# Kernel tuning notes

Hardware: AMD Instinct MI355X
Metric: run time of the kernel (lower is better)

## Reference

```python
"""Hybrid decoder trunk: two layers of parallel head-group token mixing (Hymba style) plus a squared-ReLU MLP.

Each layer:
  h   = RMSNorm(x)
  P   = h @ w_in      single combined input projection; its columns are partitioned into
        [conv B | conv C | conv h | ret q | ret k | ret v | ret gate | mla c_q | mla c_kv | mla k_rope]
  A   = B * dwconv3(C * h_conv)                       short gated causal convolution, 256 channels
  Rt  = swish(g) * GroupRMS(chunkwise retention)      4 heads, per-head decay gamma_h
  M   = multi-head latent attention (low-rank q / kv, decoupled rotary key, QK-norm), 8 heads
  x   = x + concat(A, Rt, M) @ w_out                  single output projection
  x   = x + relu(RMSNorm(x) @ w_mlp_in)^2 @ w_mlp_out
16 learned meta tokens are prepended before layer 1 (positions 0..15) and dropped at the end.

Inputs:  x (BATCH, SEQ, D_MODEL) float32 and per-layer parameters stacked on a leading DEPTH axis.
Output:  (BATCH, SEQ, D_MODEL).
"""
import math
import jax, jax.numpy as jnp
from jax import lax

D_MODEL = 1024
BATCH = 32
SEQ = 2048
DEPTH = 2

N_META = 16
CHUNK = 128
Q_BLOCK = 128
CONV_W = 256
CONV_K = 3
RET_HEADS = 4
RET_DK = 64
RET_DV = 64
MLA_HEADS = 8
MLA_NOPE = 64
MLA_ROPE = 32
MLA_V = 64
MLA_QK = MLA_NOPE + MLA_ROPE
Q_LORA = 256
KV_LORA = 128
MIX_OUT = CONV_W + RET_HEADS * RET_DV + MLA_HEADS * MLA_V
D_FF = 4 * D_MODEL
ROPE_BASE = 10000.0
NORM_EPS = 1e-6
IN_SIZES = (CONV_W, CONV_W, CONV_W,
            RET_HEADS * RET_DK, RET_HEADS * RET_DK, RET_HEADS * RET_DV, RET_HEADS * RET_DV,
            Q_LORA, KV_LORA, MLA_ROPE)
D_IN = sum(IN_SIZES)


def rms_norm(x, g):
    xf = x.astype(jnp.float32)
    y = xf * lax.rsqrt(jnp.mean(jnp.square(xf), axis=-1, keepdims=True) + NORM_EPS)
    return (y * g.astype(jnp.float32)).astype(x.dtype)


def rope_tables(n_pos, dim, dtype):
    inv = 1.0 / (ROPE_BASE ** (jnp.arange(0, dim, 2, dtype=jnp.float32) / dim))
    ang = jnp.arange(n_pos, dtype=jnp.float32)[:, None] * inv[None, :]
    return jnp.cos(ang).astype(dtype), jnp.sin(ang).astype(dtype)


def apply_rope(x, cos, sin):
    x1, x2 = jnp.split(x, 2, axis=-1)
    c = cos[None, :, None, :]
    s = sin[None, :, None, :]
    return jnp.concatenate([x1 * c - x2 * s, x2 * c + x1 * s], axis=-1)


def causal_dwconv(u, w):
    return lax.conv_general_dilated(
        u, w[:, None, :].astype(u.dtype), window_strides=(1,), padding=[(CONV_K - 1, 0)],
        dimension_numbers=('NWC', 'WIO', 'NWC'), feature_group_count=u.shape[-1])


def chunkwise_retention(q, k, v):
    B, T, H, dk = q.shape
    dv = v.shape[-1]
    pad = CHUNK - N_META
    f32 = jnp.float32
    padw = ((0, 0), (pad, 0), (0, 0), (0, 0))
    qp = jnp.pad(q.astype(f32), padw)
    kp = jnp.pad(k.astype(f32), padw)
    vp = jnp.pad(v.astype(f32), padw)
    n = (T + pad) // CHUNK

    def to_chunks(a):
        return a.reshape(B, n, CHUNK, H, a.shape[-1]).transpose(1, 0, 3, 2, 4)

    log_g = jnp.log1p(-jnp.exp2(-5.0 - jnp.arange(H, dtype=f32)))
    idx = jnp.arange(CHUNK, dtype=f32)
    diff = idx[:, None] - idx[None, :]
    decay = jnp.where(diff >= 0, jnp.exp(jnp.maximum(diff, 0.0)[None] * log_g[:, None, None]), 0.0)
    xi = jnp.exp((idx[None, :] + 1.0) * log_g[:, None])[..., None]
    zeta = jnp.exp((CHUNK - 1.0 - idx[None, :]) * log_g[:, None])[..., None]
    chunk_decay = jnp.exp(CHUNK * log_g)[:, None, None]

    def step(state, xs):
        qc, kc, vc = xs
        scores = jnp.einsum('bhid,bhjd->bhij', qc, kc) * decay
        inner = jnp.einsum('bhij,bhje->bhie', scores, vc)
        cross = jnp.einsum('bhid,bhde->bhie', qc, state) * xi
        new_state = chunk_decay * state + jnp.einsum('bhjd,bhje->bhde', kc * zeta, vc)
        return new_state, inner + cross

    state0 = jnp.zeros((B, H, dk, dv), f32)
    _, out = lax.scan(step, state0, (to_chunks(qp), to_chunks(kp), to_chunks(vp)))
    out = out.transpose(1, 0, 3, 2, 4).reshape(B, n * CHUNK, H, dv)[:, pad:]
    return out.astype(q.dtype)


def block_causal_attention(q, k, v):
    T = q.shape[1]
    scale = 1.0 / math.sqrt(q.shape[-1])
    bounds = [(0, N_META)] + [(s, min(s + Q_BLOCK, T)) for s in range(N_META, T, Q_BLOCK)]
    outs = []
    for s, e in bounds:
        qb, kb, vb = q[:, s:e], k[:, :e], v[:, :e]
        logits = jnp.einsum('bqhd,bkhd->bhqk', qb, kb).astype(jnp.float32) * scale
        mask = jnp.arange(e)[None, :] <= jnp.arange(s, e)[:, None]
        p = jax.nn.softmax(jnp.where(mask, logits, -jnp.inf), axis=-1).astype(vb.dtype)
        outs.append(jnp.einsum('bhqk,bkhd->bqhd', p, vb))
    return jnp.concatenate(outs, axis=1)


def hybrid_layer(x, cos_r, sin_r, cos_m, sin_m, attn_norm_g, w_in, conv_w, ret_gn_g,
                 q_norm_g, w_uq, kv_norm_g, w_ukv, q_head_norm_g, k_head_norm_g, w_out,
                 mlp_norm_g, w_mlp_in, w_mlp_out):
    B, T, _ = x.shape
    h = rms_norm(x, attn_norm_g)
    proj = h @ w_in
    offs = []
    acc = 0
    for sz in IN_SIZES[:-1]:
        acc += sz
        offs.append(acc)
    cb, cc, ch, rq, rk, rv, rg, cq, ckv, kr = jnp.split(proj, offs, axis=-1)

    y_conv = cb * causal_dwconv(cc * ch, conv_w)

    q_r = apply_rope(rq.reshape(B, T, RET_HEADS, RET_DK), cos_r, sin_r)
    k_r = apply_rope(rk.reshape(B, T, RET_HEADS, RET_DK), cos_r, sin_r) * (RET_DK ** -0.5)
    v_r = rv.reshape(B, T, RET_HEADS, RET_DV)
    o_r = rms_norm(chunkwise_retention(q_r, k_r, v_r), ret_gn_g)
    y_ret = jax.nn.silu(rg) * o_r.reshape(B, T, RET_HEADS * RET_DV)

    q_m = (rms_norm(cq, q_norm_g) @ w_uq).reshape(B, T, MLA_HEADS, MLA_QK)
    kv = (rms_norm(ckv, kv_norm_g) @ w_ukv).reshape(B, T, MLA_HEADS, MLA_NOPE + MLA_V)
    k_nope, v_m = kv[..., :MLA_NOPE], kv[..., MLA_NOPE:]
    k_rope = jnp.broadcast_to(kr[:, :, None, :], (B, T, MLA_HEADS, MLA_ROPE))
    k_m = jnp.concatenate([k_nope, k_rope], axis=-1)
    q_m = rms_norm(q_m, q_head_norm_g)
    k_m = rms_norm(k_m, k_head_norm_g)
    q_m = jnp.concatenate([q_m[..., :MLA_NOPE], apply_rope(q_m[..., MLA_NOPE:], cos_m, sin_m)], axis=-1)
    k_m = jnp.concatenate([k_m[..., :MLA_NOPE], apply_rope(k_m[..., MLA_NOPE:], cos_m, sin_m)], axis=-1)
    y_mla = block_causal_attention(q_m, k_m, v_m).reshape(B, T, MLA_HEADS * MLA_V)

    x = x + jnp.concatenate([y_conv, y_ret, y_mla], axis=-1) @ w_out

    u = rms_norm(x, mlp_norm_g) @ w_mlp_in
    return x + jnp.square(jax.nn.relu(u)) @ w_mlp_out


def setup_inputs(seed: int = 0) -> dict:
    key = jax.random.key(seed)
    ks = jax.random.split(key, 16)
    nrm = jax.random.normal

    def gain(k, shape):
        return 1.0 + 0.02 * nrm(k, shape, jnp.float32)

    return {
        "x": nrm(ks[0], (BATCH, SEQ, D_MODEL), jnp.float32),
        "meta_tokens": nrm(ks[1], (N_META, D_MODEL), jnp.float32),
        "attn_norm_g": gain(ks[2], (DEPTH, D_MODEL)),
        "w_in": nrm(ks[3], (DEPTH, D_MODEL, D_IN), jnp.float32) * D_MODEL ** -0.5,
        "conv_w": nrm(ks[4], (DEPTH, CONV_K, CONV_W), jnp.float32) * CONV_K ** -0.5,
        "ret_gn_g": gain(ks[5], (DEPTH, RET_HEADS, RET_DV)),
        "q_norm_g": gain(ks[6], (DEPTH, Q_LORA)),
        "w_uq": nrm(ks[7], (DEPTH, Q_LORA, MLA_HEADS * MLA_QK), jnp.float32) * Q_LORA ** -0.5,
        "kv_norm_g": gain(ks[8], (DEPTH, KV_LORA)),
        "w_ukv": nrm(ks[9], (DEPTH, KV_LORA, MLA_HEADS * (MLA_NOPE + MLA_V)), jnp.float32) * KV_LORA ** -0.5,
        "q_head_norm_g": gain(ks[10], (DEPTH, MLA_QK)),
        "k_head_norm_g": gain(ks[11], (DEPTH, MLA_QK)),
        "w_out": nrm(ks[12], (DEPTH, MIX_OUT, D_MODEL), jnp.float32) * MIX_OUT ** -0.5,
        "mlp_norm_g": gain(ks[13], (DEPTH, D_MODEL)),
        "w_mlp_in": nrm(ks[14], (DEPTH, D_MODEL, D_FF), jnp.float32) * D_MODEL ** -0.5,
        "w_mlp_out": nrm(ks[15], (DEPTH, D_FF, D_MODEL), jnp.float32) * D_FF ** -0.5,
    }


def reference(x, meta_tokens, attn_norm_g, w_in, conv_w, ret_gn_g, q_norm_g, w_uq, kv_norm_g,
              w_ukv, q_head_norm_g, k_head_norm_g, w_out, mlp_norm_g, w_mlp_in, w_mlp_out):
    B = x.shape[0]
    meta = jnp.broadcast_to(meta_tokens.astype(x.dtype)[None], (B, N_META, D_MODEL))
    h = jnp.concatenate([meta, x], axis=1)
    T = h.shape[1]
    cos_r, sin_r = rope_tables(T, RET_DK, h.dtype)
    cos_m, sin_m = rope_tables(T, MLA_ROPE, h.dtype)
    for l in range(DEPTH):
        h = hybrid_layer(h, cos_r, sin_r, cos_m, sin_m, attn_norm_g[l], w_in[l], conv_w[l],
                         ret_gn_g[l], q_norm_g[l], w_uq[l], kv_norm_g[l], w_ukv[l],
                         q_head_norm_g[l], k_head_norm_g[l], w_out[l], mlp_norm_g[l],
                         w_mlp_in[l], w_mlp_out[l])
    return h[:, N_META:]
```

## Files before the change

### kernel.hip

```cpp
#include <hip/hip_runtime.h>
#include <hip/hip_cooperative_groups.h>
#include <cstdio>
#include <cstdint>
#include <cmath>
namespace cg = cooperative_groups;
#ifndef MK_MULTI
#define MK_MULTI 0
#endif
namespace pg8 {
#define PG8_LAS __attribute__((address_space(3)))
typedef unsigned short bf16_t;
typedef short bf16x8 __attribute__((ext_vector_type(8)));
typedef float f32x4 __attribute__((ext_vector_type(4)));
typedef unsigned u32x4 __attribute__((ext_vector_type(4)));
typedef unsigned u32x2 __attribute__((ext_vector_type(2)));
constexpr int BM = 256, BK = 64, HALF = 128, HTB = HALF * BK * 2  , STAGE_BYTES = 8 * HTB, NXCD = 8, WGM = 8;

__host__ __device__ __forceinline__ int lds_byte(int r, int c) { const int st = (r >> 4) * 2 + (c >> 5), rr = r & 15, cc = c & 31, ob = rr * 64 + cc * 2; return st * 1024 + (ob ^ (((ob >> 9) & 1) << 5)); }
__host__ __device__ __forceinline__ void stage_rc(int b, int& R, int& C) { const int st = b / 1024, sb = b % 1024, swz = sb ^ (((sb >> 9) & 1) << 5); R = (st >> 1) * 16 + swz / 64; C = (st & 1) * 32 + (swz % 64) / 2; }
__host__ __device__ __forceinline__ int perm32(int rho) { const int n = rho >> 4, i = rho & 15; return 8 * (i >> 2) + 4 * n + (i & 3); }

__device__ __forceinline__ int opaque_tid() { int t = threadIdx.x; asm volatile("" : "+v"(t)); return t; }
struct Unit { int pm, pn; };
struct Gemm { const bf16_t* A; const bf16_t* Bt; int M, N, K, lda; };

struct StaticOrder {
    int nM, nN, nwg, G, c;
    __host__ __device__ void init(int M, int N, int G_, int c_) { nM = M / BM; nN = N / BM; nwg = nM * nN; G = G_; c = c_; }
    __host__ __device__ bool next(int i, Unit& u) const {
        const long L = (long)i * G + c; if (L >= nwg) return false;
        int wgid = (int)L; { const int q = nwg / NXCD, r = nwg % NXCD, xcd = wgid % NXCD, off = wgid / NXCD; wgid = (xcd < r ? xcd * (q + 1) : r * (q + 1) + (xcd - r) * q) + off; }
        const int nig = WGM * nN, gid = wgid / nig, fm = gid * WGM, gsz = (nM - fm) < WGM ? (nM - fm) : WGM;
        u.pm = fm + ((wgid % nig) % gsz); u.pn = (wgid % nig) / gsz; return true;
    }
    __device__ __forceinline__ void a_ready(const Unit&) const {}
    __device__ __forceinline__ void done(const Unit&) const {}
};

__device__ __forceinline__ unsigned cvt_pk_bf16(float lo, float hi) { unsigned r; asm volatile("v_cvt_pk_bf16_f32 %0, %1, %2" : "=v"(r) : "v"(lo), "v"(hi)); return r; }
struct EpiAny {
    static constexpr bool AFTER_DRAIN = false;
    int mode, perm; bf16_t* O; int ldc; bf16_t* xr; float* out; float* ssx; const float* rs_src; float* ssq; float* sskv;
    __device__ __forceinline__ void operator()(const f32x4 (&acc)[2][2][4][2], const Unit& u, int wr, int wc, int fr, int fq) const {
        if (mode < 2) {
            const int row0 = u.pm * BM + wr * 64 + fr; const int col0 = u.pn * BM + wc * 32 + 8 * fq; const bool sq = mode == 1;
            const int sstile = ssq ? (u.pn == 7 ? 1 : (u.pn == 8 ? 2 : 0)) : 0;
#pragma unroll
            for (int ai = 0; ai < 2; ++ai)
#pragma unroll
                for (int m = 0; m < 4; ++m) { const int row = row0 + ai * HALF + m * 16; bf16_t* rowp = O + (size_t)row * ldc + col0;
                    float rs = 1.f;
                    if (rs_src) { const f32x4* p = (const f32x4*)(rs_src + (size_t)row * 16); const f32x4 a = (p[0] + p[1]) + (p[2] + p[3]); rs = 1.0f / sqrtf(((a[0] + a[1]) + (a[2] + a[3])) * (1.f / 1024.f) + 1e-6f); }
                    float part = 0.f;
#pragma unroll
                    for (int bj = 0; bj < 2; ++bj) { f32x4 v0 = acc[ai][bj][m][0] * rs, v1 = acc[ai][bj][m][1] * rs;
                        if (sq) {
#pragma unroll
                            for (int e = 0; e < 4; ++e) { const float a = fmaxf(v0[e], 0.f), b = fmaxf(v1[e], 0.f); v0[e] = a * a; v1[e] = b * b; } }
                        if (sstile == 1 || (sstile == 2 && bj == 0)) part += ((v0[0] * v0[0] + v0[1] * v0[1]) + (v0[2] * v0[2] + v0[3] * v0[3])) + ((v1[0] * v1[0] + v1[1] * v1[1]) + (v1[2] * v1[2] + v1[3] * v1[3]));
                        u32x4 w; w.x = cvt_pk_bf16(v0[0], v0[1]); w.y = cvt_pk_bf16(v0[2], v0[3]); w.z = cvt_pk_bf16(v1[0], v1[1]); w.w = cvt_pk_bf16(v1[2], v1[3]);
                        *(u32x4*)(rowp + bj * HALF) = w; }
                    if (sstile) { part += __shfl_xor(part, 16); part += __shfl_xor(part, 32); if (fq == 0) (sstile == 1 ? ssq : sskv)[(size_t)row * 4 + wc] = part; }
                }
        } else {
            const int col0 = u.pn * BM + wc * 32 + 4 * fq; const bool toout = mode == 3;
#pragma unroll
            for (int ai = 0; ai < 2; ++ai)
#pragma unroll
                for (int m = 0; m < 4; ++m) { const int r = u.pm * BM + ai * HALF + wr * 64 + m * 16 + fr; bf16_t* xp = xr + (size_t)r * 1024 + col0; float* op = out + (size_t)r * 1024 + col0; float part = 0.f;
#pragma unroll
                    for (int bj = 0; bj < 2; ++bj)
#pragma unroll
                        for (int n = 0; n < 2; ++n) { const u32x2 xw = *(const u32x2*)(xp + bj * HALF + n * 16);
                            f32x4 v = acc[ai][bj][m][n]; v[0] += __uint_as_float(xw.x << 16); v[1] += __uint_as_float(xw.x & 0xffff0000u); v[2] += __uint_as_float(xw.y << 16); v[3] += __uint_as_float(xw.y & 0xffff0000u);
                            if (toout) *(f32x4*)(op + bj * HALF + n * 16) = v;
                            else { part += (v[0] * v[0] + v[1] * v[1]) + (v[2] * v[2] + v[3] * v[3]); u32x2 w; w.x = cvt_pk_bf16(v[0], v[1]); w.y = cvt_pk_bf16(v[2], v[3]); *(u32x2*)(xp + bj * HALF + n * 16) = w; } }
                    if (!toout) { part += __shfl_xor(part, 16); part += __shfl_xor(part, 32); if (fq == 0) ssx[(size_t)r * 16 + u.pn * 4 + wc] = part; }
                    asm volatile("" ::: "memory"); }
        }
    }
};

template <class Epi, class Sched, bool ALIGN_EPI = false, bool SP2 = false>
__device__ __forceinline__ void gemm_phase(PG8_LAS unsigned char* lds, const Gemm g, const Sched& S, const Epi& E, const int tid_in) {
    int tid_o = tid_in; asm volatile("" : "+v"(tid_o));
    const int tid = tid_o, wid = __builtin_amdgcn_readfirstlane(tid >> 6), lane = tid & 63, wr = wid >> 2, wc = wid & 3, fr = lane & 15, fq = lane >> 4;
    const int K = g.K, nt = K / BK;
    unsigned voffA[2], voffB[2];
#pragma unroll
    for (int i = 0; i < 2; ++i) { int R, C; stage_rc(tid * 16 + i * 8192, R, C); const int Rb = E.perm ? ((R & ~31) + perm32(R & 31)) : R;
        voffA[i] = (unsigned)(R * g.lda + C) * 2u; voffB[i] = (unsigned)(Rb * K + C) * 2u; }
    const size_t kstep = (size_t)(BK * 2);
    const size_t hstepA = (size_t)HALF * g.lda * 2, hstepB = (size_t)HALF * K * 2;
    const size_t tstepA = 2 * hstepA, tstepB = 2 * hstepB;
    const unsigned ldsw = (unsigned)wid * 1024u;
    const int aoff = lds_byte(wr * 64 + fr, fq * 8), boff = lds_byte(wc * 32 + fr, fq * 8);
#define PG8_SA(b, h) (((b) * 2 + (h)) * HTB)
#define PG8_SB(b, h) ((4 + (b) * 2 + (h)) * HTB)
#define PG8_STAGE(bufoff, gbase, voff) do { _Pragma("unroll") for (int _i = 0; _i < 2; ++_i) \
        __builtin_amdgcn_global_load_lds((const unsigned*)((const char*)(gbase) + (voff)[_i]), (PG8_LAS unsigned*)(lds + (bufoff) + ldsw + _i * 8192), 16, 0, 0); } while (0)
#define PG8_LDA(dst, b, h) do { _Pragma("unroll") for (int m = 0; m < 4; ++m) _Pragma("unroll") for (int k = 0; k < 2; ++k) dst[m][k] = *(const PG8_LAS bf16x8*)(lds + PG8_SA(b, h) + aoff + m * 2048 + k * 1024); } while (0)
#define PG8_LDB(dst, b, h) do { _Pragma("unroll") for (int n = 0; n < 2; ++n) _Pragma("unroll") for (int k = 0; k < 2; ++k) dst[n][k] = *(const PG8_LAS bf16x8*)(lds + PG8_SB(b, h) + boff + n * 2048 + k * 1024); } while (0)
#define PG8_MMA(ai, bj, At, Bt) do { __builtin_amdgcn_s_setprio(1); _Pragma("unroll") for (int m = 0; m < 4; ++m) _Pragma("unroll") for (int n = 0; n < 2; ++n) _Pragma("unroll") for (int k = 0; k < 2; ++k) \
        acc[ai][bj][m][n] = __builtin_amdgcn_mfma_f32_16x16x32_bf16(Bt[n][k], At[m][k], acc[ai][bj][m][n], 0, 0, 0); __builtin_amdgcn_s_setprio(0); } while (0)
#define PG8_WAIT_V(n) asm volatile("s_waitcnt vmcnt(" #n ")" ::: "memory")
#define PG8_WAIT_L(n) asm volatile("s_waitcnt lgkmcnt(" #n ")" ::: "memory")
#define PG8_BAR __builtin_amdgcn_s_barrier()
#define PG8_SCHED __builtin_amdgcn_sched_barrier(0)
    Unit cur, nxt; int ui = 0;
    if (!S.next(0, cur)) return;
    f32x4 acc[2][2][4][2];
#pragma unroll
    for (int a = 0; a < 2; ++a)
#pragma unroll
        for (int b = 0; b < 2; ++b)
#pragma unroll
            for (int m = 0; m < 4; ++m)
#pragma unroll
                for (int n = 0; n < 2; ++n) acc[a][b][m][n] = (f32x4){0.f, 0.f, 0.f, 0.f};
    bf16x8 At[4][2], B0[2][2], B1[2][2];
    const char* cA = (const char*)g.A + (size_t)cur.pm * tstepA; const char* cB = (const char*)g.Bt + (size_t)cur.pn * tstepB;
    S.a_ready(cur);
    if constexpr (SP2) {
        PG8_STAGE(PG8_SB(0, 0), cB, voffB); PG8_STAGE(PG8_SB(0, 1), cB + hstepB, voffB); PG8_STAGE(PG8_SA(0, 0), cA, voffA); PG8_STAGE(PG8_SA(0, 1), cA + hstepA, voffA);
        if (wr == 1) PG8_BAR;
        PG8_WAIT_V(2); PG8_BAR;
        PG8_STAGE(PG8_SB(1, 0), cB + kstep, voffB); PG8_STAGE(PG8_SA(1, 0), cA + kstep, voffA); PG8_STAGE(PG8_SB(1, 1), cB + hstepB + kstep, voffB);
        PG8_WAIT_V(6); PG8_BAR;
    } else {
        PG8_STAGE(PG8_SB(0, 0), cB, voffB); PG8_STAGE(PG8_SA(0, 0), cA, voffA); PG8_STAGE(PG8_SB(0, 1), cB + hstepB, voffB); PG8_STAGE(PG8_SA(0, 1), cA + hstepA, voffA);
        if (wr == 1) PG8_BAR;
        PG8_WAIT_V(4); PG8_BAR;
        PG8_STAGE(PG8_SB(1, 0), cB + kstep, voffB); PG8_STAGE(PG8_SA(1, 0), cA + kstep, voffA); PG8_STAGE(PG8_SB(1, 1), cB + hstepB + kstep, voffB);
        PG8_WAIT_V(6); PG8_BAR;
    }
    for (;;) {
        const bool has_next = S.next(ui + 1, nxt);
        const char* nA = has_next ? (const char*)g.A + (size_t)nxt.pm * tstepA : cA; const char* nB = has_next ? (const char*)g.Bt + (size_t)nxt.pn * tstepB : cB;
        for (int t = 0; t < nt; t += 2) {
            const bool last = (t == nt - 2);
            const char* a1 = cA + (size_t)(t + 1) * kstep;
            const char* a2 = last ? nA : cA + (size_t)(t + 2) * kstep; const char* b2 = last ? nB : cB + (size_t)(t + 2) * kstep;
            const char* a3 = a2 + kstep; const char* b3 = b2 + kstep;
            if (last && has_next) S.a_ready(nxt);
            if constexpr (SP2) {
            PG8_LDB(B0, 0, 0); PG8_LDB(B1, 0, 1); PG8_SCHED; PG8_LDA(At, 0, 0); PG8_STAGE(PG8_SA(1, 1), a1 + hstepA, voffA);
            PG8_WAIT_V(8); PG8_WAIT_L(0); PG8_BAR; PG8_MMA(0, 0, At, B0); PG8_MMA(0, 1, At, B1); PG8_BAR; PG8_SCHED;
            PG8_LDA(At, 0, 1); PG8_STAGE(PG8_SB(0, 0), b2, voffB); PG8_STAGE(PG8_SB(0, 1), b2 + hstepB, voffB); PG8_STAGE(PG8_SA(0, 0), a2, voffA);
            PG8_WAIT_V(8); PG8_WAIT_L(0); PG8_BAR; PG8_MMA(1, 0, At, B0); PG8_MMA(1, 1, At, B1); PG8_BAR; PG8_SCHED;
            PG8_LDB(B0, 1, 0); PG8_LDB(B1, 1, 1); PG8_SCHED; PG8_LDA(At, 1, 0); PG8_STAGE(PG8_SA(0, 1), a2 + hstepA, voffA);
            PG8_WAIT_V(8); PG8_WAIT_L(0); PG8_BAR; PG8_MMA(0, 0, At, B0); PG8_MMA(0, 1, At, B1); PG8_BAR; PG8_SCHED;
            PG8_LDA(At, 1, 1); PG8_STAGE(PG8_SB(1, 0), b3, voffB); PG8_STAGE(PG8_SB(1, 1), b3 + hstepB, voffB); PG8_STAGE(PG8_SA(1, 0), a3, voffA);
            PG8_WAIT_V(8); PG8_WAIT_L(0); PG8_BAR; PG8_MMA(1, 0, At, B0); PG8_MMA(1, 1, At, B1); PG8_BAR; PG8_SCHED;
            } else {
            PG8_LDB(B0, 0, 0); PG8_SCHED; PG8_LDA(At, 0, 0); PG8_STAGE(PG8_SA(1, 1), a1 + hstepA, voffA);
            PG8_WAIT_L(8); PG8_BAR; PG8_WAIT_L(0); PG8_MMA(0, 0, At, B0); PG8_BAR; PG8_SCHED;
            PG8_LDB(B1, 0, 1); PG8_STAGE(PG8_SB(0, 0), b2, voffB);
            PG8_BAR; PG8_WAIT_L(0); PG8_MMA(0, 1, At, B1); PG8_BAR;
            PG8_LDA(At, 0, 1); PG8_STAGE(PG8_SA(0, 0), a2, voffA);
            PG8_BAR; PG8_WAIT_L(0); PG8_MMA(1, 0, At, B0); PG8_BAR; PG8_SCHED;
            PG8_STAGE(PG8_SB(0, 1), b2 + hstepB, voffB);
            PG8_WAIT_V(6); PG8_BAR; PG8_MMA(1, 1, At, B1); PG8_BAR;
            PG8_LDB(B0, 1, 0); PG8_SCHED; PG8_LDA(At, 1, 0); PG8_STAGE(PG8_SA(0, 1), a2 + hstepA, voffA);
            PG8_WAIT_L(8); PG8_BAR; PG8_WAIT_L(0); PG8_MMA(0, 0, At, B0); PG8_BAR; PG8_SCHED;
            PG8_LDB(B1, 1, 1); PG8_STAGE(PG8_SB(1, 0), b3, voffB);
            PG8_BAR; PG8_WAIT_L(0); PG8_MMA(0, 1, At, B1); PG8_BAR;
            PG8_LDA(At, 1, 1); PG8_STAGE(PG8_SA(1, 0), a3, voffA);
            PG8_BAR; PG8_WAIT_L(0); PG8_MMA(1, 0, At, B0); PG8_BAR; PG8_SCHED;
            PG8_STAGE(PG8_SB(1, 1), b3 + hstepB, voffB);
            PG8_WAIT_V(6); PG8_BAR; PG8_MMA(1, 1, At, B1); PG8_BAR;
            }
        }
        if constexpr (ALIGN_EPI) { if (wr == 0) PG8_BAR; }
        if constexpr (!Epi::AFTER_DRAIN) { E(acc, cur, wr, wc, fr, fq); S.done(cur); }
        if (!has_next) break;
#pragma unroll
        for (int a = 0; a < 2; ++a)
#pragma unroll
            for (int b = 0; b < 2; ++b)
#pragma unroll
                for (int m = 0; m < 4; ++m)
#pragma unroll
                    for (int n = 0; n < 2; ++n) acc[a][b][m][n] = (f32x4){0.f, 0.f, 0.f, 0.f};
        cur = nxt; cA = nA; cB = nB; ++ui;
        if constexpr (ALIGN_EPI) { if (wr == 1) PG8_BAR; }
    }
    PG8_WAIT_V(0);
    if constexpr (!ALIGN_EPI) { if (wr == 0) PG8_BAR; }
    PG8_BAR;
    if constexpr (Epi::AFTER_DRAIN) { E.fused(acc, cur, wr, wc, fr, fq, lds, wid, lane); S.done(cur); }
#undef PG8_SA
#undef PG8_SB
#undef PG8_STAGE
#undef PG8_LDA
#undef PG8_LDB
#undef PG8_MMA
#undef PG8_WAIT_V
#undef PG8_WAIT_L
#undef PG8_BAR
#undef PG8_SCHED
}
}

#define GAS __attribute__((address_space(1)))
#define LAS __attribute__((address_space(3)))
typedef unsigned short bf16;
typedef unsigned u32x4 __attribute__((ext_vector_type(4)));
typedef unsigned u32x2 __attribute__((ext_vector_type(2)));
typedef float f32x4 __attribute__((ext_vector_type(4)));
typedef float f32x2 __attribute__((ext_vector_type(2)));
typedef short bf16x8 __attribute__((ext_vector_type(8)));
typedef float f32x16 __attribute__((ext_vector_type(16)));
constexpr int DM = 1024, BATCH = 32, SEQ = 2048, NMETA = 16, TT = SEQ + NMETA, DIN = 2208, DINP = 2304, DFF = 4096, DEPTH = 2;
constexpr int MREAL = BATCH * SEQ, MR0 = MREAL, MV = MREAL + NMETA, M = MREAL + 256;
static_assert(MREAL % 256 == 0, "row tiles");
__device__ __forceinline__ int rowof(int b, int t) { return t < NMETA ? MR0 + t : b * SEQ + (t - NMETA); }
constexpr int C_CB = 0, C_CC = 256, C_CH = 512, C_RQ = 768, C_RK = 1024, C_RV = 1280, C_RG = 1536, C_CQ = 1792, C_CKV = 2048, C_KR = 2176;
constexpr float EPS = 1e-6f;
constexpr float QSCALE = 0.10206207261596575f * 1.4426950408889634f;
constexpr size_t MiB = 1u << 20;
constexpr size_t WS_RT = 1 * MiB, WS_MT = 1 * MiB + 768 * 1024;
constexpr size_t WS_WIN = 4 * MiB, WS_WUQ = 13 * MiB, WS_WUKV = 14 * MiB, WS_WOUT = 15 * MiB, WS_W1 = 19 * MiB, WS_W2 = 35 * MiB;
constexpr size_t WS_X = 52 * MiB, WS_XN = 310 * MiB, WS_PROJ = 440 * MiB, WS_QRAW = 731 * MiB, WS_KV = 828 * MiB, WS_H = 440 * MiB, WS_SSX = 958 * MiB, WS_SSQ = 964 * MiB, WS_SSKV = 966 * MiB, WS_END = 968 * MiB;
static_assert(WS_X + (size_t)M * DM * 4 <= WS_XN && WS_XN + (size_t)M * DM * 2 <= WS_PROJ && WS_PROJ + (size_t)M * DINP * 2 <= WS_QRAW && WS_QRAW + (size_t)M * 768 * 2 <= WS_KV &&
              WS_KV + (size_t)M * 1024 * 2 <= WS_SSX && WS_H + (size_t)M * DFF * 2 <= WS_SSX && WS_SSX + (size_t)M * 64 <= WS_SSQ && WS_SSQ + (size_t)M * 16 <= WS_SSKV && WS_SSKV + (size_t)M * 16 <= WS_END, "d_ws map");
constexpr int NWAVES = 8, LDS_BYTES = 147456;

__device__ __forceinline__ unsigned f2bf(float f) { unsigned u = __builtin_bit_cast(unsigned, f); return (u + 0x7fffu + ((u >> 16) & 1u)) >> 16; }
__device__ __forceinline__ unsigned pk2(float lo, float hi) { return f2bf(lo) | (f2bf(hi) << 16); }
__device__ __forceinline__ float bflo(unsigned w) { return __uint_as_float(w << 16); }
__device__ __forceinline__ float bfhi(unsigned w) { return __uint_as_float(w & 0xffff0000u); }
__device__ __forceinline__ float bf1(bf16 h) { return __uint_as_float((unsigned)h << 16); }
__device__ __forceinline__ float wave_sum(float v) {
#pragma unroll
    for (int o = 1; o < 64; o <<= 1) v += __shfl_xor(v, o);
    return v;
}
__device__ __forceinline__ float half_sum(float v) {
#pragma unroll
    for (int o = 1; o < 32; o <<= 1) v += __shfl_xor(v, o);
    return v;
}

namespace att {
typedef float f32x2_t __attribute__((ext_vector_type(2))); typedef __bf16 bf16x2_t __attribute__((ext_vector_type(2)));
__device__ __forceinline__ unsigned cvtpk(float lo, float hi) { f32x2_t v = {lo, hi}; bf16x2_t b = __builtin_convertvector(v, bf16x2_t); return __builtin_bit_cast(unsigned, b); }
constexpr int VP = 144;
__device__ __forceinline__ float xhalf_max(float v) { auto rr = __builtin_amdgcn_permlane32_swap(__float_as_uint(v), __float_as_uint(v), false, false); return fmaxf(__uint_as_float(rr[0]), __uint_as_float(rr[1])); }
__device__ __forceinline__ float xhalf_sum(float v) { auto rr = __builtin_amdgcn_permlane32_swap(__float_as_uint(v), __float_as_uint(v), false, false); return __uint_as_float(rr[0]) + __uint_as_float(rr[1]); }
template <int DQK, bool SM>
__device__ __forceinline__ void unit(LAS unsigned char* lds, const bf16* Q, int ldq, const bf16* K, int ldk, const bf16* V, int ldv, bf16* O, int ldo,
                                     const bf16* G, int ldg, const float* gain, float lg2, int b, int q0, int qend, const int tid_in) {
    constexpr int KP = DQK * 2 + 16, CH = DQK / 8, ND = DQK / 16, KB = 64 * KP, VB = 64 * VP, SB = KB + VB;
    int tid_o = tid_in; asm volatile("" : "+v"(tid_o));
    const int tid = tid_o, lane = tid & 63, wid = __builtin_amdgcn_readfirstlane(tid >> 6), r32 = lane & 31, hi = lane >> 5;
    const int q0w = q0 + 32 * wid, tq = q0w + r32;
    const bool wact = q0w < qend;
    bf16x8 qr[ND];
    const int qrow = rowof(b, tq < TT ? tq : TT - 1);
    { const bf16* qp = Q + (size_t)qrow * ldq + 8 * hi;
#pragma unroll
      for (int d0 = 0; d0 < ND; ++d0) qr[d0] = *(const bf16x8*)(qp + 16 * d0); }
    const int ntiles = (qend - 1) / 64 + 1;
    const int nw = wact ? ((q0w + 31) / 64 + 1 < ntiles ? (q0w + 31) / 64 + 1 : ntiles) : 0;
    const int nfull = (q0w + 1) / 64;
    const int kkey0 = tid / CH, kch0 = tid % CH, kkey1 = (tid + 512) / CH, kch1 = (tid + 512) % CH;
    const bool has2 = (64 * CH > 512) && (tid + 512 < 64 * CH);
    const int vkey = tid & 63, vch = tid >> 6;
    const int pr32 = (r32 & 0x13) | ((r32 & 4) << 1) | ((r32 & 8) >> 1);
    const int koff = pr32 * KP + 16 * hi, voff = KB + r32 * VP + 16 * hi;
    u32x4 kreg0, kreg1 = {0u, 0u, 0u, 0u}, vreg;
#define ATT_LOAD(j) do { int r0_ = 64 * (j) + kkey0; r0_ = r0_ < TT ? r0_ : TT - 1; kreg0 = *(const u32x4*)(K + (size_t)rowof(b, r0_) * ldk + 8 * kch0); \
        if (has2) { int r1_ = 64 * (j) + kkey1; r1_ = r1_ < TT ? r1_ : TT - 1; kreg1 = *(const u32x4*)(K + (size_t)rowof(b, r1_) * ldk + 8 * kch1); } \
        int rv_ = 64 * (j) + vkey; rv_ = rv_ < TT ? rv_ : TT - 1; vreg = *(const u32x4*)(V + (size_t)rowof(b, rv_) * ldv + 8 * vch); } while (0)
#define ATT_STORE(so) do { *(LAS u32x4*)(lds + (so) + kkey0 * KP + 16 * kch0) = kreg0; if (has2) *(LAS u32x4*)(lds + (so) + kkey1 * KP + 16 * kch1) = kreg1; \
        LAS unsigned char* vd_ = lds + (so) + KB + (8 * vch) * VP + 2 * vkey; \
        _Pragma("unroll") for (int i_ = 0; i_ < 8; ++i_) { const unsigned w_ = vreg[i_ >> 1]; *(LAS unsigned short*)(vd_ + i_ * VP) = (unsigned short)((i_ & 1) ? (w_ >> 16) : (w_ & 0xffffu)); } } while (0)
#define ATT_KREAD(so) do { const LAS unsigned char* kb_ = lds + (so) + koff; \
        _Pragma("unroll") for (int d0 = 0; d0 < ND; ++d0) { kf0[d0] = *(const LAS bf16x8*)(kb_ + 32 * d0); kf1[d0] = *(const LAS bf16x8*)(kb_ + 32 * KP + 32 * d0); } } while (0)
#define ATT_VREAD(so) do { const LAS unsigned char* vb_ = lds + (so) + voff; \
        _Pragma("unroll") for (int ks = 0; ks < 4; ++ks) { vf0[ks] = *(const LAS bf16x8*)(vb_ + 32 * ks); vf1[ks] = *(const LAS bf16x8*)(vb_ + 32 * VP + 32 * ks); } } while (0)
#define ATT_QKM(S0, S1) do { \
        _Pragma("unroll") for (int r_ = 0; r_ < 16; ++r_) { S0[r_] = 0.f; S1[r_] = 0.f; } \
        _Pragma("unroll") for (int d0 = 0; d0 < ND; ++d0) { \
            S0 = __builtin_amdgcn_mfma_f32_32x32x16_bf16(kf0[d0], qr[d0], S0, 0, 0, 0); S1 = __builtin_amdgcn_mfma_f32_32x32x16_bf16(kf1[d0], qr[d0], S1, 0, 0, 0); } } while (0)
#define ATT_TILE(j, so, MASK) do { const int kbase_ = 64 * (j) + 8 * hi; \
        if (SM) { \
            if (MASK) { _Pragma("unroll") for (int r = 0; r < 16; ++r) { const int kk = kbase_ + 16 * (r >> 3) + (r & 7); if (kk > tq) s0[r] = -INFINITY; if (kk + 32 > tq) s1[r] = -INFINITY; } } \
            float mx = fmaxf(s0[0], s1[0]); \
            _Pragma("unroll") for (int r = 1; r < 16; ++r) mx = fmaxf(mx, fmaxf(s0[r], s1[r])); \
            mx = xhalf_max(mx); \
            const float mn = fmaxf(m_run, mx), alpha = __builtin_amdgcn_exp2f(m_run - mn); m_run = mn; \
            float ps = 0.f; \
            _Pragma("unroll") for (int r = 0; r < 16; ++r) { s0[r] = __builtin_amdgcn_exp2f(s0[r] - mn); s1[r] = __builtin_amdgcn_exp2f(s1[r] - mn); ps += s0[r] + s1[r]; } \
            l_run = l_run * alpha + ps; \
            _Pragma("unroll") for (int r = 0; r < 16; ++r) { o0[r] *= alpha; o1[r] *= alpha; } \
        } else { \
            const float rf0 = __builtin_amdgcn_exp2f(lg2 * (float)(tq - kbase_)), rf1 = rf0 * c32; \
            _Pragma("unroll") for (int r = 0; r < 16; ++r) { s0[r] = (s0[r] * cfac[r]) * rf0; s1[r] = (s1[r] * cfac[r]) * rf1; } \
            if (MASK) { _Pragma("unroll") for (int r = 0; r < 16; ++r) { const int kk = kbase_ + 16 * (r >> 3) + (r & 7); if (kk > tq) s0[r] = 0.f; if (kk + 32 > tq) s1[r] = 0.f; } } \
        } \
        u32x4 pw[4]; \
        _Pragma("unroll") for (int ks = 0; ks < 2; ++ks) { \
            pw[ks] = (u32x4){cvtpk(s0[8 * ks], s0[8 * ks + 1]), cvtpk(s0[8 * ks + 2], s0[8 * ks + 3]), cvtpk(s0[8 * ks + 4], s0[8 * ks + 5]), cvtpk(s0[8 * ks + 6], s0[8 * ks + 7])}; \
            pw[2 + ks] = (u32x4){cvtpk(s1[8 * ks], s1[8 * ks + 1]), cvtpk(s1[8 * ks + 2], s1[8 * ks + 3]), cvtpk(s1[8 * ks + 4], s1[8 * ks + 5]), cvtpk(s1[8 * ks + 6], s1[8 * ks + 7])}; } \
        _Pragma("unroll") for (int ks = 0; ks < 4; ++ks) { const bf16x8 pf_ = __builtin_bit_cast(bf16x8, pw[ks]); \
            o0 = __builtin_amdgcn_mfma_f32_32x32x16_bf16(vf0[ks], pf_, o0, 0, 0, 0); o1 = __builtin_amdgcn_mfma_f32_32x32x16_bf16(vf1[ks], pf_, o1, 0, 0, 0); } } while (0)
    f32x16 o0, o1, s0, s1, t0, t1; bf16x8 kf0[ND], kf1[ND], vf0[4], vf1[4];
#pragma unroll
    for (int r = 0; r < 16; ++r) { o0[r] = 0.f; o1[r] = 0.f; s0[r] = 0.f; s1[r] = 0.f; t0[r] = 0.f; t1[r] = 0.f; }
    float m_run = -INFINITY, l_run = 0.f;
    float cfac[16]; const float c32 = SM ? 0.f : __builtin_amdgcn_exp2f(-32.f * lg2);
#pragma unroll
    for (int r = 0; r < 16; ++r) cfac[r] = SM ? 0.f : __builtin_amdgcn_exp2f(-lg2 * (float)(16 * (r >> 3) + (r & 7)));
    int so_c = 0, so_n = SB, so_nn = 2 * SB;
    ATT_LOAD(0); ATT_STORE(0);
    if (ntiles > 1) { ATT_LOAD(1); ATT_STORE(SB); }
    __syncthreads();
    if (nw > 0) { ATT_KREAD(0); __builtin_amdgcn_sched_barrier(0); ATT_QKM(s0, s1); }
    for (int j = 0; j < ntiles; ++j) {
        if (j + 2 < ntiles) ATT_LOAD(j + 2);
        if (j + 1 < nw && j < nfull) {
            if (SM || wid < 4) {
                ATT_KREAD(so_n); ATT_VREAD(so_c); __builtin_amdgcn_sched_barrier(0);
                ATT_QKM(t0, t1);
                ATT_TILE(j, so_c, false);
            } else {
                ATT_VREAD(so_c); __builtin_amdgcn_sched_barrier(0);
                ATT_TILE(j, so_c, false); __builtin_amdgcn_sched_barrier(0);
                ATT_KREAD(so_n); __builtin_amdgcn_sched_barrier(0);
                ATT_QKM(t0, t1);
            }
#pragma unroll
            for (int r = 0; r < 16; ++r) { s0[r] = t0[r]; s1[r] = t1[r]; }
        } else if (j < nw) {
            if (j + 1 < nw) { ATT_KREAD(so_n); ATT_VREAD(so_c); __builtin_amdgcn_sched_barrier(0); ATT_QKM(t0, t1); } else { ATT_VREAD(so_c); }
            ATT_TILE(j, so_c, true);
#pragma unroll
            for (int r = 0; r < 16; ++r) { s0[r] = t0[r]; s1[r] = t1[r]; }
        }
        if (j + 2 < ntiles) ATT_STORE(so_nn);
        __syncthreads();
        { const int t_ = so_c; so_c = so_n; so_n = so_nn; so_nn = t_; }
    }
#undef ATT_LOAD
#undef ATT_STORE
#undef ATT_KREAD
#undef ATT_VREAD
#undef ATT_QKM
#undef ATT_TILE
    if (wact) {
        if (SM) {
            const float l = xhalf_sum(l_run), inv = 1.f / l;
            if (tq < qend) { bf16* op = O + (size_t)qrow * ldo + 4 * hi;
#pragma unroll
                for (int g = 0; g < 4; ++g) {
                    u32x2 a, bq; a.x = cvtpk(o0[4 * g] * inv, o0[4 * g + 1] * inv); a.y = cvtpk(o0[4 * g + 2] * inv, o0[4 * g + 3] * inv);
                    bq.x = cvtpk(o1[4 * g] * inv, o1[4 * g + 1] * inv); bq.y = cvtpk(o1[4 * g + 2] * inv, o1[4 * g + 3] * inv);
                    *(u32x2*)(op + 8 * g) = a; *(u32x2*)(op + 32 + 8 * g) = bq; } }
        } else {
            float ss = 0.f;
#pragma unroll
            for (int r = 0; r < 16; ++r) ss += o0[r] * o0[r] + o1[r] * o1[r];
            ss = xhalf_sum(ss);
            const float rs = 1.0f / sqrtf(ss * (1.f / 64.f) + EPS);
            if (tq < qend) { bf16* op = O + (size_t)qrow * ldo + 4 * hi; const bf16* gp = G + (size_t)qrow * ldg + 4 * hi; const float* gn = gain + 4 * hi;
#pragma unroll
                for (int g = 0; g < 4; ++g) {
#pragma unroll
                    for (int db = 0; db < 2; ++db) {
                        const u32x2 gw = *(const u32x2*)(gp + 32 * db + 8 * g); const f32x4 ga = *(const f32x4*)(gn + 32 * db + 8 * g);
                        float gv[4] = {bflo(gw.x), bfhi(gw.x), bflo(gw.y), bfhi(gw.y)}; float y[4];
#pragma unroll
                        for (int e = 0; e < 4; ++e) { const float ov = db ? o1[4 * g + e] : o0[4 * g + e]; const float sg = gv[e] / (1.f + __expf(-gv[e])); y[e] = ov * rs * ga[e] * sg; }
                        u32x2 w; w.x = cvtpk(y[0], y[1]); w.y = cvtpk(y[2], y[3]); *(u32x2*)(op + 32 * db + 8 * g) = w; } } }
        }
    }
}
}

struct Args { const float* in[16]; float* out; unsigned char* ws; int ph_lo, ph_hi; };
typedef const __attribute__((address_space(4))) Args* KArgsP;
#define RT   ((f32x2*)(ws + WS_RT))
#define MT   ((f32x2*)(ws + WS_MT))
#define WIN  ((bf16*)(ws + WS_WIN))
#define WUQ  ((bf16*)(ws + WS_WUQ))
#define WUKV ((bf16*)(ws + WS_WUKV))
#define WOUT ((bf16*)(ws + WS_WOUT))
#define W1   ((bf16*)(ws + WS_W1))
#define W2   ((bf16*)(ws + WS_W2))
#define XR   ((bf16*)(ws + WS_X))
#define XN   ((bf16*)(ws + WS_XN))
#define MIX  ((bf16*)(ws + WS_XN))
#define PROJ ((bf16*)(ws + WS_PROJ))
#define QRAW ((bf16*)(ws + WS_QRAW))
#define KVR  ((bf16*)(ws + WS_KV))
#define HB   ((bf16*)(ws + WS_H))
#define SSX  ((float*)(ws + WS_SSX))
#define SSQ  ((float*)(ws + WS_SSQ))
#define SSKV ((float*)(ws + WS_SSKV))
enum { I_X = 0, I_META, I_ANG, I_WIN, I_CONVW, I_RETG, I_QNG, I_WUQ, I_KVNG, I_WUKV, I_QHG, I_KHG, I_WOUT, I_MLPG, I_W1, I_W2 };
constexpr int NPP = 7, NPHASE = 1 + NPP * DEPTH;

__device__ __forceinline__ void p0_transpose_item(const float* W, const float* gk, int K, int N, bf16* WT, LAS float* scr, int item, int lane) {
    const int nblk = N / 32, kb = item / nblk, nb = item % nblk, k0 = 64 * kb, n0 = 32 * nb;
#pragma unroll 8
    for (int i = 0; i < 32; ++i) { const int kk = 2 * i + (lane >> 5); const float gv = gk ? gk[k0 + kk] : 1.f; scr[kk * 33 + (lane & 31)] = W[(size_t)(k0 + kk) * N + n0 + (lane & 31)] * gv; }
    asm volatile("s_waitcnt lgkmcnt(0)" ::: "memory");
    const int c = lane & 7;
#pragma unroll
    for (int j = 0; j < 4; ++j) { const int n = (lane >> 3) + 8 * j; const LAS float* s = scr + (8 * c) * 33 + n;
        u32x4 o; o.x = pk2(s[0 * 33], s[1 * 33]); o.y = pk2(s[2 * 33], s[3 * 33]); o.z = pk2(s[4 * 33], s[5 * 33]); o.w = pk2(s[6 * 33], s[7 * 33]);
        *(u32x4*)(WT + (size_t)(n0 + n) * K + k0 + 8 * c) = o; }
    asm volatile("s_waitcnt lgkmcnt(0)" ::: "memory");
}
__device__ __forceinline__ void row_prep(const float* xrow, bf16* orow, float* ss16, int lane) {
    const f32x4* xr = (const f32x4*)xrow + lane;
    f32x4 v[4]; float s = 0.f;
#pragma unroll
    for (int j = 0; j < 4; ++j) { v[j] = xr[64 * j]; s += (v[j].x * v[j].x + v[j].y * v[j].y) + (v[j].z * v[j].z + v[j].w * v[j].w); }
    const float tot = wave_sum(s);
    if (lane < 16) ss16[lane] = lane == 0 ? tot : 0.f;
    unsigned long long* o8 = (unsigned long long*)orow + lane;
#pragma unroll
    for (int j = 0; j < 4; ++j) o8[64 * j] = (unsigned long long)att::cvtpk(v[j].x, v[j].y) | ((unsigned long long)att::cvtpk(v[j].z, v[j].w) << 32);
}
__device__ __forceinline__ f32x2 cossin(float ang) {
    const float n = rintf(ang * 0.15915494309189535f);
    float r = fmaf(-n, 6.28125f, ang); r = fmaf(-n, 0.0019353071795864769f, r);
    const float rev = r * 0.15915494309189535f;
    f32x2 o; o.x = __builtin_amdgcn_cosf(rev); o.y = __builtin_amdgcn_sinf(rev); return o;
}

struct EpiMeta { int mode, need_rs; bf16* O; int ldc; bf16* xr; };
__device__ __forceinline__ void meta_gemm(const bf16* A, int lda, const bf16* Bt, int N, int K, const EpiMeta& E, int gw, int NGW, int lane) {
    for (int n = gw; n < N; n += NGW) {
        float acc[16], ssa[16];
#pragma unroll
        for (int r = 0; r < 16; ++r) { acc[r] = 0.f; ssa[r] = 0.f; }
        for (int c = lane; c < K / 8; c += 64) {
            const u32x4 w = *(const u32x4*)(Bt + (size_t)n * K + 8 * c);
            float wf[8];
#pragma unroll
            for (int e = 0; e < 4; ++e) { wf[2 * e] = bflo(w[e]); wf[2 * e + 1] = bfhi(w[e]); }
#pragma unroll
            for (int r = 0; r < 16; ++r) { const u32x4 a = *(const u32x4*)(A + (size_t)r * lda + 8 * c);
#pragma unroll
                for (int e = 0; e < 4; ++e) { const float a0 = bflo(a[e]), a1 = bfhi(a[e]); acc[r] += a0 * wf[2 * e] + a1 * wf[2 * e + 1]; ssa[r] += a0 * a0 + a1 * a1; } }
        }
        float mine = 0.f, myss = 0.f;
#pragma unroll
        for (int r = 0; r < 16; ++r) { const float s = wave_sum(acc[r]), q = E.need_rs ? wave_sum(ssa[r]) : 0.f; if (lane == r) { mine = s; myss = q; } }
        if (lane < 16) { const int r = lane;
            if (E.mode < 2) { float v = mine * (E.need_rs ? 1.0f / sqrtf(myss * (1.f / 1024.f) + EPS) : 1.f); if (E.mode == 1) { v = fmaxf(v, 0.f); v = v * v; } E.O[(size_t)(MR0 + r) * E.ldc + n] = (bf16)f2bf(v); }
            else { bf16* p = E.xr + (size_t)(MR0 + r) * DM + n; *p = (bf16)f2bf(bf1(*p) + mine); } }
    }
}

__global__ void __launch_bounds__(NWAVES * 64, 2) hybrid_fwd(Args args) {
    extern __shared__ __attribute__((aligned(16))) unsigned char lds_raw[];
    LAS unsigned char* lds = (LAS unsigned char*)lds_raw;
    cg::grid_group grid = cg::this_grid();
    const int G = gridDim.x, NGW = G * NWAVES;
    const int wave_s = __builtin_amdgcn_readfirstlane((int)threadIdx.x >> 6);
    const int lo = args.ph_lo, hi = args.ph_hi;
    for (int ph = lo; ph < hi; ++ph) {
        KArgsP ap = (KArgsP)__builtin_amdgcn_kernarg_segment_ptr(); asm volatile("" : "+s"(ap));
        unsigned char* const ws = ap->ws;
        int wave = wave_s; asm volatile("" : "+s"(wave));
        int lane = (int)__builtin_amdgcn_mbcnt_hi(~0u, __builtin_amdgcn_mbcnt_lo(~0u, 0u)); asm volatile("" : "+v"(lane));
        const int tid = wave * 64 + lane, gw = blockIdx.x * NWAVES + wave;
        const int l = ph == 0 ? 0 : (ph - 1) / NPP, k = ph == 0 ? -1 : (ph - 1) % NPP;
        if (k == -1) {
            LAS float* scr = (LAS float*)(lds + wave * 16384);
            constexpr int I_IN = 16 * 69, I_UQ = 4 * 24, I_UKV = 2 * 32, I_O = 16 * 32, I_1 = 16 * 128, I_2 = 64 * 32, I_L = I_IN + I_UQ + I_UKV + I_O + I_1 + I_2;
            for (int it = gw; it < DEPTH * I_L; it += NGW) {
                const int ll = it / I_L; int r = it - ll * I_L;
                if (r < I_IN) { p0_transpose_item(ap->in[I_WIN] + (size_t)ll * DM * DIN, ap->in[I_ANG] + ll * DM, DM, DIN, WIN + (size_t)ll * DINP * DM, scr, r, lane); continue; } r -= I_IN;
                if (r < I_UQ) { p0_transpose_item(ap->in[I_WUQ] + (size_t)ll * 256 * 768, ap->in[I_QNG] + ll * 256, 256, 768, WUQ + (size_t)ll * 768 * 256, scr, r, lane); continue; } r -= I_UQ;
                if (r < I_UKV) { p0_transpose_item(ap->in[I_WUKV] + (size_t)ll * 128 * 1024, ap->in[I_KVNG] + ll * 128, 128, 1024, WUKV + (size_t)ll * 1024 * 128, scr, r, lane); continue; } r -= I_UKV;
                if (r < I_O) { p0_transpose_item(ap->in[I_WOUT] + (size_t)ll * DM * DM, nullptr, DM, DM, WOUT + (size_t)ll * DM * DM, scr, r, lane); continue; } r -= I_O;
                if (r < I_1) { p0_transpose_item(ap->in[I_W1] + (size_t)ll * DM * DFF, ap->in[I_MLPG] + ll * DM, DM, DFF, W1 + (size_t)ll * DFF * DM, scr, r, lane); continue; } r -= I_1;
                p0_transpose_item(ap->in[I_W2] + (size_t)ll * DFF * DM, nullptr, DFF, DM, W2 + (size_t)ll * DM * DFF, scr, r, lane);
            }
            for (int it = gw; it < DEPTH * (DINP - DIN); it += NGW) {
                const int ll = it / (DINP - DIN), r = DIN + it % (DINP - DIN); u32x4* p = (u32x4*)(WIN + ((size_t)ll * DINP + r) * DM) + lane;
                u32x4 z = {0u, 0u, 0u, 0u}; asm volatile("" : "+v"(z));
                p[0] = z; p[64] = z;
            }
            for (int e = blockIdx.x * 512 + tid; e < TT * 32; e += G * 512) { const int t = e >> 5, i = e & 31; const float inv = exp2f(-13.287712379549449f * (float)(2 * i) * (1.f / 64.f)); RT[e] = cossin((float)t * inv); }
            for (int e = blockIdx.x * 512 + tid; e < TT * 16; e += G * 512) { const int t = e >> 4, i = e & 15; const float inv = exp2f(-13.287712379549449f * (float)(2 * i) * (1.f / 32.f)); MT[e] = cossin((float)t * inv); }
            for (int m = gw; m < MV; m += NGW) {
                const float* src = m >= MR0 ? ap->in[I_META] + (size_t)(m - MR0) * DM : ap->in[I_X] + (size_t)m * DM;
                row_prep(src, XR + (size_t)m * DM, SSX + (size_t)m * 16, lane); }
        } else if (k == 0 || k == 1 || k == 4 || k == 5 || k == 6) {
            const int ng = k == 1 ? 2 : 1;
            for (int gi = 0; gi < ng; ++gi) {
                pg8::Gemm g; pg8::EpiAny E; E.xr = XR; E.out = ap->out; E.O = nullptr; E.ldc = 0; E.ssx = SSX; E.rs_src = nullptr; E.ssq = nullptr; E.sskv = nullptr;
                EpiMeta Em; Em.need_rs = 0; Em.O = nullptr; Em.ldc = 0; Em.xr = XR;
                if (k == 0)      { g = pg8::Gemm{XR, WIN + (size_t)l * DINP * DM, MREAL, DINP, DM, DM}; E.mode = 0; E.perm = 1; E.O = PROJ; E.ldc = DINP; E.rs_src = SSX; E.ssq = SSQ; E.sskv = SSKV; Em.need_rs = 1; }
                else if (k == 1 && gi == 0) { g = pg8::Gemm{PROJ + C_CQ, WUQ + (size_t)l * 768 * 256, MREAL, 768, 256, DINP}; E.mode = 0; E.perm = 1; E.O = QRAW; E.ldc = 768; }
                else if (k == 1) { g = pg8::Gemm{PROJ + C_CKV, WUKV + (size_t)l * 1024 * 128, MREAL, 1024, 128, DINP}; E.mode = 0; E.perm = 1; E.O = KVR; E.ldc = 1024; }
                else if (k == 4) { g = pg8::Gemm{MIX, WOUT + (size_t)l * DM * DM, MREAL, DM, DM, DM}; E.mode = 2; E.perm = 0; }
                else if (k == 5) { g = pg8::Gemm{XR, W1 + (size_t)l * DFF * DM, MREAL, DFF, DM, DM}; E.mode = 1; E.perm = 1; E.O = HB; E.ldc = DFF; E.rs_src = SSX; Em.need_rs = 1; }
                else             { g = pg8::Gemm{HB, W2 + (size_t)l * DM * DFF, MREAL, DM, DFF, DFF}; E.mode = (l == DEPTH - 1) ? 3 : 2; E.perm = 0; }
                Em.mode = E.mode; Em.O = E.O; Em.ldc = E.ldc;
                pg8::StaticOrder S; S.init(MREAL, g.N, G, (int)blockIdx.x);
                pg8::gemm_phase<pg8::EpiAny, pg8::StaticOrder, true, true>(lds, g, S, E, tid);
                if (E.mode != 3) meta_gemm(g.A + (size_t)MR0 * g.lda, g.lda, g.Bt, g.N, g.K, Em, gw, NGW, lane);
            }
            if (k == 1) {
                const float* cw = ap->in[I_CONVW] + l * 3 * 256;
                for (int it = blockIdx.x * 512 + tid; it < MV * 32; it += G * 512) {
                    const int m = it >> 5, c = (it & 31) * 8; const int t = m >= MR0 ? m - MR0 : (m & (SEQ - 1)) + NMETA; const bf16* pr = PROJ + (size_t)m * DINP;
                    const u32x4 cbv = *(const u32x4*)(pr + C_CB + c); float a[8];
#pragma unroll
                    for (int e = 0; e < 8; ++e) a[e] = 0.f;
#pragma unroll
                    for (int j = 0; j < 3; ++j) { const int tj = t - 2 + j; if (tj >= 0) { const int mj = (m >= MR0 || tj >= NMETA) ? m - (2 - j) : MR0 + tj;
                            const bf16* p2 = PROJ + (size_t)mj * DINP; const u32x4 ccv = *(const u32x4*)(p2 + C_CC + c), chv = *(const u32x4*)(p2 + C_CH + c);
                            const f32x4 w0 = *(const f32x4*)(cw + j * 256 + c), w1 = *(const f32x4*)(cw + j * 256 + c + 4);
#pragma unroll
                            for (int e = 0; e < 4; ++e) { const float wl = e < 2 ? w0[2 * e] : w1[2 * e - 4], wh = e < 2 ? w0[2 * e + 1] : w1[2 * e - 3];
                                a[2 * e] += wl * (bflo(ccv[e]) * bflo(chv[e])); a[2 * e + 1] += wh * (bfhi(ccv[e]) * bfhi(chv[e])); } } }
                    u32x4 o;
#pragma unroll
                    for (int e = 0; e < 4; ++e) o[e] = att::cvtpk(bflo(cbv[e]) * a[2 * e], bfhi(cbv[e]) * a[2 * e + 1]);
                    *(u32x4*)(MIX + (size_t)m * DM + c) = o;
                }
                for (int it = blockIdx.x * 512 + tid; it < MV * 32; it += G * 512) {
                    const int m = it >> 5, j = it & 31, w = j >> 4, h = (j >> 2) & 3, i0 = (j & 3) * 8; const int t = m >= MR0 ? m - MR0 : (m & (SEQ - 1)) + NMETA;
                    bf16* p = PROJ + (size_t)m * DINP + (w ? C_RK : C_RQ) + 64 * h + i0; const float sc = w ? 0.125f : 1.f;
                    const u32x4 x1 = *(const u32x4*)p, x2 = *(const u32x4*)(p + 32); const f32x4* cs = (const f32x4*)(RT + t * 32 + i0);
                    u32x4 o1, o2;
#pragma unroll
                    for (int e = 0; e < 4; ++e) { const f32x4 c4 = cs[e]; const float a0 = bflo(x1[e]), a1 = bfhi(x1[e]), b0 = bflo(x2[e]), b1 = bfhi(x2[e]);
                        o1[e] = att::cvtpk((a0 * c4.x - b0 * c4.y) * sc, (a1 * c4.z - b1 * c4.w) * sc); o2[e] = att::cvtpk((b0 * c4.x + a0 * c4.y) * sc, (b1 * c4.z + a1 * c4.w) * sc); }
                    *(u32x4*)p = o1; *(u32x4*)(p + 32) = o2;
                }
            }
        } else if (k == 2) {
            const float* qg = ap->in[I_QHG] + l * 96; const float* kg = ap->in[I_KHG] + l * 96;
            for (int it = blockIdx.x * 512 + tid; it < MV * 8; it += G * 512) {
                const int m = it >> 3, h = it & 7; const int t = m >= MR0 ? m - MR0 : (m & (SEQ - 1)) + NMETA;
                float sumq, sumkv;
                if (m < MR0) { const f32x4 sq4 = *(const f32x4*)(SSQ + (size_t)m * 4), sk4 = *(const f32x4*)(SSKV + (size_t)m * 4); sumq = (sq4.x + sq4.y) + (sq4.z + sq4.w); sumkv = (sk4.x + sk4.y) + (sk4.z + sk4.w); }
                else { sumq = 0.f; sumkv = 0.f; const bf16* pc = PROJ + (size_t)m * DINP + C_CQ;
                    for (int c = 0; c < 48; ++c) { const u32x4 v = *(const u32x4*)(pc + 8 * c); float s = 0.f;
#pragma unroll
                        for (int e = 0; e < 4; ++e) { const float a0 = bflo(v[e]), a1 = bfhi(v[e]); s += a0 * a0 + a1 * a1; }
                        if (c < 32) sumq += s; else sumkv += s; } }
                const float s_q = 1.0f / sqrtf(sumq * (1.f / 256.f) + EPS), s_kv = 1.0f / sqrtf(sumkv * (1.f / 128.f) + EPS);
                const f32x4* mt = (const f32x4*)(MT + t * 16);
                { bf16* q = QRAW + (size_t)m * 768 + 96 * h; u32x4 w[12]; float ss = 0.f;
#pragma unroll
                  for (int c = 0; c < 12; ++c) w[c] = *(const u32x4*)(q + 8 * c);
#pragma unroll
                  for (int c = 0; c < 12; ++c)
#pragma unroll
                      for (int e = 0; e < 4; ++e) { const float a0 = bflo(w[c][e]), a1 = bfhi(w[c][e]); ss += a0 * a0 + a1 * a1; }
                  const float rs = s_q * QSCALE / sqrtf(s_q * s_q * ss * (1.f / 96.f) + EPS);
#pragma unroll
                  for (int c = 0; c < 8; ++c) { u32x4 o;
#pragma unroll
                      for (int e = 0; e < 4; ++e) o[e] = att::cvtpk(bflo(w[c][e]) * rs * qg[8 * c + 2 * e], bfhi(w[c][e]) * rs * qg[8 * c + 2 * e + 1]);
                      *(u32x4*)(q + 8 * c) = o; }
#pragma unroll
                  for (int cc = 0; cc < 2; ++cc) { u32x4 o1, o2;
#pragma unroll
                      for (int e = 0; e < 4; ++e) { const int i = 8 * cc + 2 * e; const f32x4 c4 = mt[4 * cc + e];
                          const float a0 = bflo(w[8 + cc][e]) * rs * qg[64 + i], a1 = bfhi(w[8 + cc][e]) * rs * qg[64 + i + 1], b0 = bflo(w[10 + cc][e]) * rs * qg[80 + i], b1 = bfhi(w[10 + cc][e]) * rs * qg[80 + i + 1];
                          o1[e] = att::cvtpk(a0 * c4.x - b0 * c4.y, a1 * c4.z - b1 * c4.w); o2[e] = att::cvtpk(b0 * c4.x + a0 * c4.y, b1 * c4.z + a1 * c4.w); }
                      *(u32x4*)(q + 64 + 8 * cc) = o1; *(u32x4*)(q + 80 + 8 * cc) = o2; } }
                { bf16* kn = KVR + (size_t)m * 1024 + 128 * h; bf16* pr = PROJ + (size_t)m * DINP; bf16* ko = pr + 96 * h; u32x4 w[8], r[4]; float ssn = 0.f, ssr = 0.f;
#pragma unroll
                  for (int c = 0; c < 8; ++c) w[c] = *(const u32x4*)(kn + 8 * c);
#pragma unroll
                  for (int c = 0; c < 4; ++c) r[c] = *(const u32x4*)(pr + C_KR + 8 * c);
#pragma unroll
                  for (int c = 0; c < 8; ++c)
#pragma unroll
                      for (int e = 0; e < 4; ++e) { const float a0 = bflo(w[c][e]), a1 = bfhi(w[c][e]); ssn += a0 * a0 + a1 * a1; }
#pragma unroll
                  for (int c = 0; c < 4; ++c)
#pragma unroll
                      for (int e = 0; e < 4; ++e) { const float a0 = bflo(r[c][e]), a1 = bfhi(r[c][e]); ssr += a0 * a0 + a1 * a1; }
                  const float rs = 1.0f / sqrtf((s_kv * s_kv * ssn + ssr) * (1.f / 96.f) + EPS), rn = rs * s_kv;
#pragma unroll
                  for (int c = 0; c < 8; ++c) { u32x4 o;
#pragma unroll
                      for (int e = 0; e < 4; ++e) o[e] = att::cvtpk(bflo(w[c][e]) * rn * kg[8 * c + 2 * e], bfhi(w[c][e]) * rn * kg[8 * c + 2 * e + 1]);
                      *(u32x4*)(ko + 8 * c) = o; }
#pragma unroll
                  for (int cc = 0; cc < 2; ++cc) { u32x4 o1, o2;
#pragma unroll
                      for (int e = 0; e < 4; ++e) { const int i = 8 * cc + 2 * e; const f32x4 c4 = mt[4 * cc + e];
                          const float a0 = bflo(r[cc][e]) * rs * kg[64 + i], a1 = bfhi(r[cc][e]) * rs * kg[64 + i + 1], b0 = bflo(r[2 + cc][e]) * rs * kg[80 + i], b1 = bfhi(r[2 + cc][e]) * rs * kg[80 + i + 1];
                          o1[e] = att::cvtpk(a0 * c4.x - b0 * c4.y, a1 * c4.z - b1 * c4.w); o2[e] = att::cvtpk(b0 * c4.x + a0 * c4.y, b1 * c4.z + a1 * c4.w); }
                      *(u32x4*)(ko + 64 + 8 * cc) = o1; *(u32x4*)(ko + 80 + 8 * cc) = o2; }
#pragma unroll
                  for (int c = 0; c < 8; ++c) { const u32x4 v = *(const u32x4*)(kn + 64 + 8 * c); u32x4 o;
#pragma unroll
                      for (int e = 0; e < 4; ++e) o[e] = att::cvtpk(bflo(v[e]) * s_kv, bfhi(v[e]) * s_kv);
                      *(u32x4*)(kn + 64 + 8 * c) = o; } }
            }
        } else {
            for (int item = blockIdx.x; item < 524; item += G) {
                if (item < 256 || (item >= 512 && item < 520)) { const bool meta = item >= 512; const int b = meta ? 0 : item >> 3, h = item & 7;
                    const bf16* Qp = QRAW + 96 * h; const bf16* Kp = PROJ + 96 * h; const bf16* Vp = KVR + 128 * h + 64; bf16* Op = MIX + 512 + 64 * h;
                    if (meta) att::unit<96, true>(lds, Qp, 768, Kp, DINP, Vp, 1024, Op, DM, nullptr, 0, nullptr, 0.f, b, 0, 16, tid);
                    else for (int blk = 8; blk >= 1; --blk) { const int q0 = 16 + 256 * (blk - 1);
                        att::unit<96, true>(lds, Qp, 768, Kp, DINP, Vp, 1024, Op, DM, nullptr, 0, nullptr, 0.f, b, q0, q0 + 256, tid); }
                } else { const bool meta = item >= 520; const int it = item - 256, bh = it >> 1, hf = it & 1, b = meta ? 0 : bh >> 2, h = meta ? item - 520 : bh & 3;
                    const bf16* Pp = PROJ + 64 * h; bf16* Op = MIX + 256 + 64 * h; const float* gn = ap->in[I_RETG] + l * 256 + 64 * h;
                    const float lg2 = log2f(1.0f - exp2f(-5.0f - (float)h)); const unsigned bm = hf ? 0x0CCu : 0x132u;
                    if (meta) att::unit<64, false>(lds, Pp + C_RQ, DINP, Pp + C_RK, DINP, Pp + C_RV, DINP, Op, DM, Pp + C_RG, DINP, gn, lg2, b, 0, 16, tid);
                    else for (int blk = 8; blk >= 1; --blk) { if (!((bm >> blk) & 1u)) continue; const int q0 = 16 + 256 * (blk - 1);
                        att::unit<64, false>(lds, Pp + C_RQ, DINP, Pp + C_RK, DINP, Pp + C_RV, DINP, Op, DM, Pp + C_RG, DINP, gn, lg2, b, q0, q0 + 256, tid); }
                }
            }
        }
        if (ph + 1 < hi) grid.sync();
    }
}

extern "C" void kernel_launch(void* const* d_in, const int* in_sizes, int n_in, void* d_out, int out_size, void* d_ws, size_t ws_size, hipStream_t stream) {
    static int grid = 0;
    if (grid == 0) {
        if (n_in != 16 || out_size != MREAL * DM || ws_size < WS_END) { fprintf(stderr, "kernel_launch: unexpected shapes (n_in %d, out %d, ws %zu)\n", n_in, out_size, ws_size); grid = -1; return; }
        int dev = 0, cus = 0, per_cu = 0;
        if (hipGetDevice(&dev) != hipSuccess || hipDeviceGetAttribute(&cus, hipDeviceAttributeMultiprocessorCount, dev) != hipSuccess) { grid = -1; return; }
        if (hipFuncSetAttribute((const void*)hybrid_fwd, hipFuncAttributeMaxDynamicSharedMemorySize, LDS_BYTES) != hipSuccess) { fprintf(stderr, "kernel_launch: hipFuncSetAttribute failed\n"); grid = -1; return; }
        if (hipOccupancyMaxActiveBlocksPerMultiprocessor(&per_cu, (const void*)hybrid_fwd, NWAVES * 64, LDS_BYTES) != hipSuccess || per_cu < 1) { fprintf(stderr, "kernel_launch: occupancy query says %d\n", per_cu); per_cu = 1; }
        (void)hipGetLastError();
        grid = cus;
    }
    if (grid < 0) return;
    Args a{};
    for (int i = 0; i < 16; ++i) a.in[i] = (const float*)d_in[i];
    a.out = (float*)d_out; a.ws = (unsigned char*)d_ws;
#if MK_MULTI
    for (int ph = 0; ph < NPHASE; ++ph) { a.ph_lo = ph; a.ph_hi = ph + 1; hipLaunchKernelGGL(hybrid_fwd, dim3(grid), dim3(NWAVES * 64), LDS_BYTES, stream, a); }
#else
    a.ph_lo = 0; a.ph_hi = NPHASE;
    void* kargs[] = {&a};
    const hipError_t e = hipLaunchCooperativeKernel((const void*)hybrid_fwd, dim3(grid), dim3(NWAVES * 64), kargs, LDS_BYTES, stream);
    if (e != hipSuccess) fprintf(stderr, "kernel_launch: cooperative launch failed: %s (grid %d)\n", hipGetErrorString(e), grid);
#endif
}
```

Baseline: 5.373 ms.

## Fuse MLA query norm and rope into attention; batch epilogue loads and reductions

The per-head query RMSNorm, gain and rotary step moves out of the elementwise phase and into the attention unit's Q load. The phase now only stores a per-row scale, which removes a read-modify-write pass over the query buffer. The softmax attention path now reads K and V fragments straight from LDS inside the MFMA loops instead of prefetching them into registers. The GEMM epilogues also change: they load the row-scale partials and the residual values up front, and they use permlane swaps for the cross-lane sums instead of shuffles. The costs are extra register pressure, extra LDS reads in the inner loop, and the q normalisation being redone for each query block.

```diff
diff --git a/kernel.hip b/kernel.hip
--- a/kernel.hip
+++ b/kernel.hip
@@ -38,6 +38,10 @@
 };
 
 __device__ __forceinline__ unsigned cvt_pk_bf16(float lo, float hi) { unsigned r; asm volatile("v_cvt_pk_bf16_f32 %0, %1, %2" : "=v"(r) : "v"(lo), "v"(hi)); return r; }
+__device__ __forceinline__ float fq_sum(float v) {
+    auto a = __builtin_amdgcn_permlane16_swap(__float_as_uint(v), __float_as_uint(v), false, false); v = __uint_as_float(a[0]) + __uint_as_float(a[1]);
+    auto b = __builtin_amdgcn_permlane32_swap(__float_as_uint(v), __float_as_uint(v), false, false); return __uint_as_float(b[0]) + __uint_as_float(b[1]);
+}
 struct EpiAny {
     static constexpr bool AFTER_DRAIN = false;
     int mode, perm; bf16_t* O; int ldc; bf16_t* xr; float* out; float* ssx; const float* rs_src; float* ssq; float* sskv;
@@ -45,13 +49,28 @@
         if (mode < 2) {
             const int row0 = u.pm * BM + wr * 64 + fr; const int col0 = u.pn * BM + wc * 32 + 8 * fq; const bool sq = mode == 1;
             const int sstile = ssq ? (u.pn == 7 ? 1 : (u.pn == 8 ? 2 : 0)) : 0;
+            float rsv[2][4];
+            if (rs_src) {
+                f32x4 pq[2][4];
+#pragma unroll
+                for (int ai = 0; ai < 2; ++ai)
+#pragma unroll
+                    for (int m = 0; m < 4; ++m) pq[ai][m] = *(const f32x4*)(rs_src + (size_t)(row0 + ai * HALF + m * 16) * 16 + 4 * fq);
+#pragma unroll
+                for (int ai = 0; ai < 2; ++ai)
+#pragma unroll
+                    for (int m = 0; m < 4; ++m) { const f32x4 a = pq[ai][m]; rsv[ai][m] = 1.0f / sqrtf(fq_sum((a[0] + a[1]) + (a[2] + a[3])) * (1.f / 1024.f) + 1e-6f); }
+            } else {
+#pragma unroll
+                for (int ai = 0; ai < 2; ++ai)
+#pragma unroll
+                    for (int m = 0; m < 4; ++m) rsv[ai][m] = 1.f;
+            }
 #pragma unroll
             for (int ai = 0; ai < 2; ++ai)
 #pragma unroll
                 for (int m = 0; m < 4; ++m) { const int row = row0 + ai * HALF + m * 16; bf16_t* rowp = O + (size_t)row * ldc + col0;
-                    float rs = 1.f;
-                    if (rs_src) { const f32x4* p = (const f32x4*)(rs_src + (size_t)row * 16); const f32x4 a = (p[0] + p[1]) + (p[2] + p[3]); rs = 1.0f / sqrtf(((a[0] + a[1]) + (a[2] + a[3])) * (1.f / 1024.f) + 1e-6f); }
-                    float part = 0.f;
+                    const float rs = rsv[ai][m]; float part = 0.f;
 #pragma unroll
                     for (int bj = 0; bj < 2; ++bj) { f32x4 v0 = acc[ai][bj][m][0] * rs, v1 = acc[ai][bj][m][1] * rs;
                         if (sq) {
@@ -60,23 +79,32 @@
                         if (sstile == 1 || (sstile == 2 && bj == 0)) part += ((v0[0] * v0[0] + v0[1] * v0[1]) + (v0[2] * v0[2] + v0[3] * v0[3])) + ((v1[0] * v1[0] + v1[1] * v1[1]) + (v1[2] * v1[2] + v1[3] * v1[3]));
                         u32x4 w; w.x = cvt_pk_bf16(v0[0], v0[1]); w.y = cvt_pk_bf16(v0[2], v0[3]); w.z = cvt_pk_bf16(v1[0], v1[1]); w.w = cvt_pk_bf16(v1[2], v1[3]);
                         *(u32x4*)(rowp + bj * HALF) = w; }
-                    if (sstile) { part += __shfl_xor(part, 16); part += __shfl_xor(part, 32); if (fq == 0) (sstile == 1 ? ssq : sskv)[(size_t)row * 4 + wc] = part; }
+                    if (sstile) { part = fq_sum(part); if (fq == 0) (sstile == 1 ? ssq : sskv)[(size_t)row * 4 + wc] = part; }
                 }
         } else {
             const int col0 = u.pn * BM + wc * 32 + 4 * fq; const bool toout = mode == 3;
 #pragma unroll
-            for (int ai = 0; ai < 2; ++ai)
+            for (int ai = 0; ai < 2; ++ai) {
+                u32x2 xw[4][2][2];
+#pragma unroll
+                for (int m = 0; m < 4; ++m) { const bf16_t* xp = xr + (size_t)(u.pm * BM + ai * HALF + wr * 64 + m * 16 + fr) * 1024 + col0;
+#pragma unroll
+                    for (int bj = 0; bj < 2; ++bj)
+#pragma unroll
+                        for (int n = 0; n < 2; ++n) xw[m][bj][n] = *(const u32x2*)(xp + bj * HALF + n * 16); }
 #pragma unroll
                 for (int m = 0; m < 4; ++m) { const int r = u.pm * BM + ai * HALF + wr * 64 + m * 16 + fr; bf16_t* xp = xr + (size_t)r * 1024 + col0; float* op = out + (size_t)r * 1024 + col0; float part = 0.f;
 #pragma unroll
                     for (int bj = 0; bj < 2; ++bj)
 #pragma unroll
-                        for (int n = 0; n < 2; ++n) { const u32x2 xw = *(const u32x2*)(xp + bj * HALF + n * 16);
-                            f32x4 v = acc[ai][bj][m][n]; v[0] += __uint_as_float(xw.x << 16); v[1] += __uint_as_float(xw.x & 0xffff0000u); v[2] += __uint_as_float(xw.y << 16); v[3] += __uint_as_float(xw.y & 0xffff0000u);
+                        for (int n = 0; n < 2; ++n) { const u32x2 w0 = xw[m][bj][n];
+                            f32x4 v = acc[ai][bj][m][n]; v[0] += __uint_as_float(w0.x << 16); v[1] += __uint_as_float(w0.x & 0xffff0000u); v[2] += __uint_as_float(w0.y << 16); v[3] += __uint_as_float(w0.y & 0xffff0000u);
                             if (toout) *(f32x4*)(op + bj * HALF + n * 16) = v;
                             else { part += (v[0] * v[0] + v[1] * v[1]) + (v[2] * v[2] + v[3] * v[3]); u32x2 w; w.x = cvt_pk_bf16(v[0], v[1]); w.y = cvt_pk_bf16(v[2], v[3]); *(u32x2*)(xp + bj * HALF + n * 16) = w; } }
-                    if (!toout) { part += __shfl_xor(part, 16); part += __shfl_xor(part, 32); if (fq == 0) ssx[(size_t)r * 16 + u.pn * 4 + wc] = part; }
-                    asm volatile("" ::: "memory"); }
+                    if (!toout) { part = fq_sum(part); if (fq == 0) ssx[(size_t)r * 16 + u.pn * 4 + wc] = part; }
+                }
+                asm volatile("" ::: "memory");
+            }
         }
     }
 };
@@ -221,9 +249,9 @@
 constexpr size_t MiB = 1u << 20;
 constexpr size_t WS_RT = 1 * MiB, WS_MT = 1 * MiB + 768 * 1024;
 constexpr size_t WS_WIN = 4 * MiB, WS_WUQ = 13 * MiB, WS_WUKV = 14 * MiB, WS_WOUT = 15 * MiB, WS_W1 = 19 * MiB, WS_W2 = 35 * MiB;
-constexpr size_t WS_X = 52 * MiB, WS_XN = 310 * MiB, WS_PROJ = 440 * MiB, WS_QRAW = 731 * MiB, WS_KV = 828 * MiB, WS_H = 440 * MiB, WS_SSX = 958 * MiB, WS_SSQ = 964 * MiB, WS_SSKV = 966 * MiB, WS_END = 968 * MiB;
+constexpr size_t WS_X = 52 * MiB, WS_XN = 310 * MiB, WS_PROJ = 440 * MiB, WS_QRAW = 731 * MiB, WS_KV = 828 * MiB, WS_H = 440 * MiB, WS_SSX = 958 * MiB, WS_SSQ = 964 * MiB, WS_SSKV = 966 * MiB, WS_SQA = 968 * MiB, WS_END = 969 * MiB;
 static_assert(WS_X + (size_t)M * DM * 4 <= WS_XN && WS_XN + (size_t)M * DM * 2 <= WS_PROJ && WS_PROJ + (size_t)M * DINP * 2 <= WS_QRAW && WS_QRAW + (size_t)M * 768 * 2 <= WS_KV &&
-              WS_KV + (size_t)M * 1024 * 2 <= WS_SSX && WS_H + (size_t)M * DFF * 2 <= WS_SSX && WS_SSX + (size_t)M * 64 <= WS_SSQ && WS_SSQ + (size_t)M * 16 <= WS_SSKV && WS_SSKV + (size_t)M * 16 <= WS_END, "d_ws map");
+              WS_KV + (size_t)M * 1024 * 2 <= WS_SSX && WS_H + (size_t)M * DFF * 2 <= WS_SSX && WS_SSX + (size_t)M * 64 <= WS_SSQ && WS_SSQ + (size_t)M * 16 <= WS_SSKV && WS_SSKV + (size_t)M * 16 <= WS_SQA && WS_SQA + (size_t)M * 4 <= WS_END, "d_ws map");
 constexpr int NWAVES = 8, LDS_BYTES = 147456;
 
 __device__ __forceinline__ unsigned f2bf(float f) { unsigned u = __builtin_bit_cast(unsigned, f); return (u + 0x7fffu + ((u >> 16) & 1u)) >> 16; }
@@ -250,7 +278,7 @@
 __device__ __forceinline__ float xhalf_sum(float v) { auto rr = __builtin_amdgcn_permlane32_swap(__float_as_uint(v), __float_as_uint(v), false, false); return __uint_as_float(rr[0]) + __uint_as_float(rr[1]); }
 template <int DQK, bool SM>
 __device__ __forceinline__ void unit(LAS unsigned char* lds, const bf16* Q, int ldq, const bf16* K, int ldk, const bf16* V, int ldv, bf16* O, int ldo,
-                                     const bf16* G, int ldg, const float* gain, float lg2, int b, int q0, int qend, const int tid_in) {
+                                     const bf16* G, int ldg, const float* gain, float lg2, int b, int q0, int qend, const int tid_in, const float* sqa, const float* qgain, const f32x2* mtab) {
     constexpr int KP = DQK * 2 + 16, CH = DQK / 8, ND = DQK / 16, KB = 64 * KP, VB = 64 * VP, SB = KB + VB;
     int tid_o = tid_in; asm volatile("" : "+v"(tid_o));
     const int tid = tid_o, lane = tid & 63, wid = __builtin_amdgcn_readfirstlane(tid >> 6), r32 = lane & 31, hi = lane >> 5;
@@ -261,6 +289,28 @@
     { const bf16* qp = Q + (size_t)qrow * ldq + 8 * hi;
 #pragma unroll
       for (int d0 = 0; d0 < ND; ++d0) qr[d0] = *(const bf16x8*)(qp + 16 * d0); }
+    if (SM) {
+        const float s_q = sqa[qrow]; const int tpos = tq < TT ? tq : TT - 1;
+        float ss = 0.f;
+#pragma unroll
+        for (int d0 = 0; d0 < ND; ++d0) { const u32x4 w = __builtin_bit_cast(u32x4, qr[d0]);
+#pragma unroll
+            for (int e = 0; e < 4; ++e) { const float a0 = bflo(w[e]), a1 = bfhi(w[e]); ss += a0 * a0 + a1 * a1; } }
+        ss = xhalf_sum(ss);
+        const float rs = s_q * QSCALE / sqrtf(s_q * s_q * ss * (1.f / 96.f) + EPS);
+#pragma unroll
+        for (int d0 = 0; d0 < 4; ++d0) { const u32x4 w = __builtin_bit_cast(u32x4, qr[d0]); const f32x4 g0 = *(const f32x4*)(qgain + 16 * d0 + 8 * hi), g1 = *(const f32x4*)(qgain + 16 * d0 + 8 * hi + 4); u32x4 o;
+            o[0] = cvtpk(bflo(w[0]) * rs * g0[0], bfhi(w[0]) * rs * g0[1]); o[1] = cvtpk(bflo(w[1]) * rs * g0[2], bfhi(w[1]) * rs * g0[3]);
+            o[2] = cvtpk(bflo(w[2]) * rs * g1[0], bfhi(w[2]) * rs * g1[1]); o[3] = cvtpk(bflo(w[3]) * rs * g1[2], bfhi(w[3]) * rs * g1[3]);
+            qr[d0] = __builtin_bit_cast(bf16x8, o); }
+        { const u32x4 w1 = __builtin_bit_cast(u32x4, qr[4]), w2 = __builtin_bit_cast(u32x4, qr[5]); const f32x4* cs = (const f32x4*)(mtab + tpos * 16 + 8 * hi);
+          const float* ga = qgain + 64 + 8 * hi; const float* gb = qgain + 80 + 8 * hi; u32x4 o1, o2;
+#pragma unroll
+          for (int e = 0; e < 4; ++e) { const f32x4 c4 = cs[e];
+              const float a0 = bflo(w1[e]) * rs * ga[2 * e], a1 = bfhi(w1[e]) * rs * ga[2 * e + 1], b0 = bflo(w2[e]) * rs * gb[2 * e], b1 = bfhi(w2[e]) * rs * gb[2 * e + 1];
+              o1[e] = cvtpk(a0 * c4.x - b0 * c4.y, a1 * c4.z - b1 * c4.w); o2[e] = cvtpk(b0 * c4.x + a0 * c4.y, b1 * c4.z + a1 * c4.w); }
+          qr[4] = __builtin_bit_cast(bf16x8, o1); qr[5] = __builtin_bit_cast(bf16x8, o2); }
+    }
     const int ntiles = (qend - 1) / 64 + 1;
     const int nw = wact ? ((q0w + 31) / 64 + 1 < ntiles ? (q0w + 31) / 64 + 1 : ntiles) : 0;
     const int nfull = (q0w + 1) / 64;
@@ -284,7 +334,11 @@
         _Pragma("unroll") for (int r_ = 0; r_ < 16; ++r_) { S0[r_] = 0.f; S1[r_] = 0.f; } \
         _Pragma("unroll") for (int d0 = 0; d0 < ND; ++d0) { \
             S0 = __builtin_amdgcn_mfma_f32_32x32x16_bf16(kf0[d0], qr[d0], S0, 0, 0, 0); S1 = __builtin_amdgcn_mfma_f32_32x32x16_bf16(kf1[d0], qr[d0], S1, 0, 0, 0); } } while (0)
-#define ATT_TILE(j, so, MASK) do { const int kbase_ = 64 * (j) + 8 * hi; \
+#define ATT_QKI(S0, S1, so) do { const LAS unsigned char* kb_ = lds + (so) + koff; \
+        _Pragma("unroll") for (int r_ = 0; r_ < 16; ++r_) { S0[r_] = 0.f; S1[r_] = 0.f; } \
+        _Pragma("unroll") for (int d0 = 0; d0 < ND; ++d0) { const bf16x8 k0_ = *(const LAS bf16x8*)(kb_ + 32 * d0), k1_ = *(const LAS bf16x8*)(kb_ + 32 * KP + 32 * d0); \
+            S0 = __builtin_amdgcn_mfma_f32_32x32x16_bf16(k0_, qr[d0], S0, 0, 0, 0); S1 = __builtin_amdgcn_mfma_f32_32x32x16_bf16(k1_, qr[d0], S1, 0, 0, 0); } } while (0)
+#define ATT_TILE(j, so, MASK, VPRE) do { const int kbase_ = 64 * (j) + 8 * hi; \
         if (SM) { \
             if (MASK) { _Pragma("unroll") for (int r = 0; r < 16; ++r) { const int kk = kbase_ + 16 * (r >> 3) + (r & 7); if (kk > tq) s0[r] = -INFINITY; if (kk + 32 > tq) s1[r] = -INFINITY; } } \
             float mx = fmaxf(s0[0], s1[0]); \
@@ -304,8 +358,10 @@
         _Pragma("unroll") for (int ks = 0; ks < 2; ++ks) { \
             pw[ks] = (u32x4){cvtpk(s0[8 * ks], s0[8 * ks + 1]), cvtpk(s0[8 * ks + 2], s0[8 * ks + 3]), cvtpk(s0[8 * ks + 4], s0[8 * ks + 5]), cvtpk(s0[8 * ks + 6], s0[8 * ks + 7])}; \
             pw[2 + ks] = (u32x4){cvtpk(s1[8 * ks], s1[8 * ks + 1]), cvtpk(s1[8 * ks + 2], s1[8 * ks + 3]), cvtpk(s1[8 * ks + 4], s1[8 * ks + 5]), cvtpk(s1[8 * ks + 6], s1[8 * ks + 7])}; } \
+        const LAS unsigned char* vb_ = lds + (so) + voff; \
         _Pragma("unroll") for (int ks = 0; ks < 4; ++ks) { const bf16x8 pf_ = __builtin_bit_cast(bf16x8, pw[ks]); \
-            o0 = __builtin_amdgcn_mfma_f32_32x32x16_bf16(vf0[ks], pf_, o0, 0, 0, 0); o1 = __builtin_amdgcn_mfma_f32_32x32x16_bf16(vf1[ks], pf_, o1, 0, 0, 0); } } while (0)
+            const bf16x8 v0_ = (VPRE) ? vf0[ks] : *(const LAS bf16x8*)(vb_ + 32 * ks), v1_ = (VPRE) ? vf1[ks] : *(const LAS bf16x8*)(vb_ + 32 * VP + 32 * ks); \
+            o0 = __builtin_amdgcn_mfma_f32_32x32x16_bf16(v0_, pf_, o0, 0, 0, 0); o1 = __builtin_amdgcn_mfma_f32_32x32x16_bf16(v1_, pf_, o1, 0, 0, 0); } } while (0)
     f32x16 o0, o1, s0, s1, t0, t1; bf16x8 kf0[ND], kf1[ND], vf0[4], vf1[4];
 #pragma unroll
     for (int r = 0; r < 16; ++r) { o0[r] = 0.f; o1[r] = 0.f; s0[r] = 0.f; s1[r] = 0.f; t0[r] = 0.f; t1[r] = 0.f; }
@@ -317,25 +373,29 @@
     ATT_LOAD(0); ATT_STORE(0);
     if (ntiles > 1) { ATT_LOAD(1); ATT_STORE(SB); }
     __syncthreads();
-    if (nw > 0) { ATT_KREAD(0); __builtin_amdgcn_sched_barrier(0); ATT_QKM(s0, s1); }
+    if (nw > 0) ATT_QKI(s0, s1, 0);
     for (int j = 0; j < ntiles; ++j) {
         if (j + 2 < ntiles) ATT_LOAD(j + 2);
         if (j + 1 < nw && j < nfull) {
-            if (SM || wid < 4) {
+            if (SM) {
+                ATT_QKI(t0, t1, so_n);
+                ATT_TILE(j, so_c, false, false);
+            } else if (wid < 4) {
                 ATT_KREAD(so_n); ATT_VREAD(so_c); __builtin_amdgcn_sched_barrier(0);
                 ATT_QKM(t0, t1);
-                ATT_TILE(j, so_c, false);
+                ATT_TILE(j, so_c, false, true);
             } else {
                 ATT_VREAD(so_c); __builtin_amdgcn_sched_barrier(0);
-                ATT_TILE(j, so_c, false); __builtin_amdgcn_sched_barrier(0);
+                ATT_TILE(j, so_c, false, true); __builtin_amdgcn_sched_barrier(0);
                 ATT_KREAD(so_n); __builtin_amdgcn_sched_barrier(0);
                 ATT_QKM(t0, t1);
             }
 #pragma unroll
             for (int r = 0; r < 16; ++r) { s0[r] = t0[r]; s1[r] = t1[r]; }
         } else if (j < nw) {
-            if (j + 1 < nw) { ATT_KREAD(so_n); ATT_VREAD(so_c); __builtin_amdgcn_sched_barrier(0); ATT_QKM(t0, t1); } else { ATT_VREAD(so_c); }
-            ATT_TILE(j, so_c, true);
+            if (SM) { if (j + 1 < nw) ATT_QKI(t0, t1, so_n); ATT_TILE(j, so_c, true, false); }
+            else { if (j + 1 < nw) { ATT_KREAD(so_n); ATT_VREAD(so_c); __builtin_amdgcn_sched_barrier(0); ATT_QKM(t0, t1); } else { ATT_VREAD(so_c); }
+                   ATT_TILE(j, so_c, true, true); }
 #pragma unroll
             for (int r = 0; r < 16; ++r) { s0[r] = t0[r]; s1[r] = t1[r]; }
         }
@@ -348,6 +408,7 @@
 #undef ATT_KREAD
 #undef ATT_VREAD
 #undef ATT_QKM
+#undef ATT_QKI
 #undef ATT_TILE
     if (wact) {
         if (SM) {
@@ -399,6 +460,7 @@
 #define SSX  ((float*)(ws + WS_SSX))
 #define SSQ  ((float*)(ws + WS_SSQ))
 #define SSKV ((float*)(ws + WS_SSKV))
+#define SQA  ((float*)(ws + WS_SQA))
 enum { I_X = 0, I_META, I_ANG, I_WIN, I_CONVW, I_RETG, I_QNG, I_WUQ, I_KVNG, I_WUKV, I_QHG, I_KHG, I_WOUT, I_MLPG, I_W1, I_W2 };
 constexpr int NPP = 7, NPHASE = 1 + NPP * DEPTH;
 
@@ -540,7 +602,7 @@
                 }
             }
         } else if (k == 2) {
-            const float* qg = ap->in[I_QHG] + l * 96; const float* kg = ap->in[I_KHG] + l * 96;
+            const float* kg = ap->in[I_KHG] + l * 96;
             for (int it = blockIdx.x * 512 + tid; it < MV * 8; it += G * 512) {
                 const int m = it >> 3, h = it & 7; const int t = m >= MR0 ? m - MR0 : (m & (SEQ - 1)) + NMETA;
                 float sumq, sumkv;
@@ -552,26 +614,7 @@
                         if (c < 32) sumq += s; else sumkv += s; } }
                 const float s_q = 1.0f / sqrtf(sumq * (1.f / 256.f) + EPS), s_kv = 1.0f / sqrtf(sumkv * (1.f / 128.f) + EPS);
                 const f32x4* mt = (const f32x4*)(MT + t * 16);
-                { bf16* q = QRAW + (size_t)m * 768 + 96 * h; u32x4 w[12]; float ss = 0.f;
-#pragma unroll
-                  for (int c = 0; c < 12; ++c) w[c] = *(const u32x4*)(q + 8 * c);
-#pragma unroll
-                  for (int c = 0; c < 12; ++c)
-#pragma unroll
-                      for (int e = 0; e < 4; ++e) { const float a0 = bflo(w[c][e]), a1 = bfhi(w[c][e]); ss += a0 * a0 + a1 * a1; }
-                  const float rs = s_q * QSCALE / sqrtf(s_q * s_q * ss * (1.f / 96.f) + EPS);
-#pragma unroll
-                  for (int c = 0; c < 8; ++c) { u32x4 o;
-#pragma unroll
-                      for (int e = 0; e < 4; ++e) o[e] = att::cvtpk(bflo(w[c][e]) * rs * qg[8 * c + 2 * e], bfhi(w[c][e]) * rs * qg[8 * c + 2 * e + 1]);
-                      *(u32x4*)(q + 8 * c) = o; }
-#pragma unroll
-                  for (int cc = 0; cc < 2; ++cc) { u32x4 o1, o2;
-#pragma unroll
-                      for (int e = 0; e < 4; ++e) { const int i = 8 * cc + 2 * e; const f32x4 c4 = mt[4 * cc + e];
-                          const float a0 = bflo(w[8 + cc][e]) * rs * qg[64 + i], a1 = bfhi(w[8 + cc][e]) * rs * qg[64 + i + 1], b0 = bflo(w[10 + cc][e]) * rs * qg[80 + i], b1 = bfhi(w[10 + cc][e]) * rs * qg[80 + i + 1];
-                          o1[e] = att::cvtpk(a0 * c4.x - b0 * c4.y, a1 * c4.z - b1 * c4.w); o2[e] = att::cvtpk(b0 * c4.x + a0 * c4.y, b1 * c4.z + a1 * c4.w); }
-                      *(u32x4*)(q + 64 + 8 * cc) = o1; *(u32x4*)(q + 80 + 8 * cc) = o2; } }
+                if (h == 0) SQA[m] = s_q;
                 { bf16* kn = KVR + (size_t)m * 1024 + 128 * h; bf16* pr = PROJ + (size_t)m * DINP; bf16* ko = pr + 96 * h; u32x4 w[8], r[4]; float ssn = 0.f, ssr = 0.f;
 #pragma unroll
                   for (int c = 0; c < 8; ++c) w[c] = *(const u32x4*)(kn + 8 * c);
@@ -608,15 +651,15 @@
             for (int item = blockIdx.x; item < 524; item += G) {
                 if (item < 256 || (item >= 512 && item < 520)) { const bool meta = item >= 512; const int b = meta ? 0 : item >> 3, h = item & 7;
                     const bf16* Qp = QRAW + 96 * h; const bf16* Kp = PROJ + 96 * h; const bf16* Vp = KVR + 128 * h + 64; bf16* Op = MIX + 512 + 64 * h;
-                    if (meta) att::unit<96, true>(lds, Qp, 768, Kp, DINP, Vp, 1024, Op, DM, nullptr, 0, nullptr, 0.f, b, 0, 16, tid);
+                    if (meta) att::unit<96, true>(lds, Qp, 768, Kp, DINP, Vp, 1024, Op, DM, nullptr, 0, nullptr, 0.f, b, 0, 16, tid, SQA, ap->in[I_QHG] + l * 96, MT);
                     else for (int blk = 8; blk >= 1; --blk) { const int q0 = 16 + 256 * (blk - 1);
-                        att::unit<96, true>(lds, Qp, 768, Kp, DINP, Vp, 1024, Op, DM, nullptr, 0, nullptr, 0.f, b, q0, q0 + 256, tid); }
+                        att::unit<96, true>(lds, Qp, 768, Kp, DINP, Vp, 1024, Op, DM, nullptr, 0, nullptr, 0.f, b, q0, q0 + 256, tid, SQA, ap->in[I_QHG] + l * 96, MT); }
                 } else { const bool meta = item >= 520; const int it = item - 256, bh = it >> 1, hf = it & 1, b = meta ? 0 : bh >> 2, h = meta ? item - 520 : bh & 3;
                     const bf16* Pp = PROJ + 64 * h; bf16* Op = MIX + 256 + 64 * h; const float* gn = ap->in[I_RETG] + l * 256 + 64 * h;
                     const float lg2 = log2f(1.0f - exp2f(-5.0f - (float)h)); const unsigned bm = hf ? 0x0CCu : 0x132u;
-                    if (meta) att::unit<64, false>(lds, Pp + C_RQ, DINP, Pp + C_RK, DINP, Pp + C_RV, DINP, Op, DM, Pp + C_RG, DINP, gn, lg2, b, 0, 16, tid);
+                    if (meta) att::unit<64, false>(lds, Pp + C_RQ, DINP, Pp + C_RK, DINP, Pp + C_RV, DINP, Op, DM, Pp + C_RG, DINP, gn, lg2, b, 0, 16, tid, nullptr, nullptr, nullptr);
                     else for (int blk = 8; blk >= 1; --blk) { if (!((bm >> blk) & 1u)) continue; const int q0 = 16 + 256 * (blk - 1);
-                        att::unit<64, false>(lds, Pp + C_RQ, DINP, Pp + C_RK, DINP, Pp + C_RV, DINP, Op, DM, Pp + C_RG, DINP, gn, lg2, b, q0, q0 + 256, tid); }
+                        att::unit<64, false>(lds, Pp + C_RQ, DINP, Pp + C_RK, DINP, Pp + C_RV, DINP, Op, DM, Pp + C_RG, DINP, gn, lg2, b, q0, q0 + 256, tid, nullptr, nullptr, nullptr); }
                 }
             }
         }
```

New measurement: 5.176 ms. -3.7%, faster.
